# Kernel optimization log

Measured on AMD Instinct MI355X. Metric: run time of the kernel, lower is better.

## Reference

```python
"""Hybrid decoder trunk: DEPTH pre-norm residual layers, each with a parallel-head-group token mixer
(gated DeltaNet head group + LongNet-style dilated sliding-window attention head group with ALiBi)
followed by a gated MLP with a causal depthwise convolution, then a final RMSNorm.

Inputs:  x (BATCH, SEQ, D_MODEL) float32 plus per-layer parameters stacked on a leading DEPTH axis.
Output:  (BATCH, SEQ, D_MODEL).
"""
import math
import jax, jax.numpy as jnp
from jax import lax
import numpy as np

D_MODEL = 1024
BATCH = 8
SEQ = 4096
DEPTH = 2

GDN_HEADS = 4
GDN_HEAD_DIM = 128
GDN_WIDTH = GDN_HEADS * GDN_HEAD_DIM
CONV_WIDTH = 4
CHUNK = 64
SWA_HEADS = 8
SWA_HEAD_DIM = 64
SWA_WIDTH = SWA_HEADS * SWA_HEAD_DIM
DILATED_CONFIGS = ((128, 1), (512, 4), (2048, 16))
BAND_BLOCK = 128
MIX_WIDTH = GDN_WIDTH + SWA_WIDTH
IN_SIZES = (3 * GDN_WIDTH, GDN_WIDTH, GDN_HEADS, GDN_HEADS, SWA_WIDTH, SWA_WIDTH, SWA_WIDTH)
IN_COLS = sum(IN_SIZES)
IN_SPLITS = tuple(int(c) for c in np.cumsum(IN_SIZES)[:-1])
D_FF = 2816
FFN_CONV_WIDTH = 3
RMS_EPS = 1e-6
L2_EPS = 1e-6


def rmsnorm(x, gain):
    xf = x.astype(jnp.float32)
    y = xf * lax.rsqrt(jnp.mean(xf * xf, axis=-1, keepdims=True) + RMS_EPS)
    return (y * gain.astype(jnp.float32)).astype(x.dtype)


def l2norm(x):
    xf = x.astype(jnp.float32)
    return xf * lax.rsqrt(jnp.sum(xf * xf, axis=-1, keepdims=True) + L2_EPS)


def causal_dwconv(x, w):
    k_width = w.shape[0]
    s = x.shape[1]
    xp = jnp.pad(x, ((0, 0), (k_width - 1, 0), (0, 0)))
    return sum(xp[:, j:j + s] * w[j] for j in range(k_width))


def alibi_slopes(n_heads):
    return jnp.asarray(2.0 ** (-8.0 * np.arange(1, n_heads + 1) / n_heads), dtype=jnp.float32)


def chunk_gated_delta_rule(q, k, v, g, beta):
    '''S_t = a_t (I - b_t k_t k_t^T) S_{t-1} + b_t k_t v_t^T ;  o_t = S_t^T q_t  (chunked WY form).
    q, k: [B, H, S, Dk] (unit norm), v: [B, H, S, Dv], g: [B, H, S] log-decay, beta: [B, H, S].'''
    bn, h, s, dk = q.shape
    dv = v.shape[-1]
    n = s // CHUNK
    q = q * dk ** -0.5
    q = q.reshape(bn, h, n, CHUNK, dk)
    k = k.reshape(bn, h, n, CHUNK, dk)
    v = v.reshape(bn, h, n, CHUNK, dv)
    beta = beta.reshape(bn, h, n, CHUNK, 1)
    g = jnp.cumsum(g.reshape(bn, h, n, CHUNK), axis=-1)
    idx = jnp.arange(CHUNK)
    causal = idx[:, None] >= idx[None, :]
    strict = idx[:, None] > idx[None, :]
    decay = jnp.exp(jnp.where(causal, g[..., :, None] - g[..., None, :], -jnp.inf))
    k_beta = k * beta
    a = jnp.where(strict, jnp.einsum('bhnik,bhnjk->bhnij', k_beta, k) * decay, 0.0)
    rhs = jnp.concatenate([v * beta, k_beta * jnp.exp(g)[..., None]], axis=-1)
    sol = lax.linalg.triangular_solve(a, rhs, left_side=True, lower=True, unit_diagonal=True)
    u, w = sol[..., :dv], sol[..., dv:]
    a_qk = jnp.where(causal, jnp.einsum('bhnik,bhnjk->bhnij', q, k) * decay, 0.0)
    q_dec = q * jnp.exp(g)[..., None]
    g_last = g[..., -1:]
    k_dec = k * jnp.exp(g_last - g)[..., None]
    decay_last = jnp.exp(g_last[..., 0])

    def step(state, inp):
        qd, wc, uc, kd, aqk, dl = inp
        v_new = uc - jnp.einsum('bhik,bhkv->bhiv', wc, state)
        o = jnp.einsum('bhik,bhkv->bhiv', qd, state) + jnp.einsum('bhij,bhjv->bhiv', aqk, v_new)
        state = state * dl[..., None, None] + jnp.einsum('bhik,bhiv->bhkv', kd, v_new)
        return state, o

    xs = tuple(jnp.moveaxis(t, 2, 0) for t in (q_dec, w, u, k_dec, a_qk, decay_last))
    state0 = jnp.zeros((bn, h, dk, dv), jnp.float32)
    _, o = lax.scan(step, state0, xs)
    return jnp.moveaxis(o, 0, 2).reshape(bn, h, s, dv)


def gated_deltanet(qkv, z, b_logit, a_logit, conv_w, a_log, dt_bias, norm_gain):
    bn, s, _ = qkv.shape
    out_dtype = z.dtype
    qkv = jax.nn.silu(causal_dwconv(qkv, conv_w))
    q, k, v = jnp.split(qkv, 3, axis=-1)
    heads = lambda t: t.reshape(bn, s, GDN_HEADS, GDN_HEAD_DIM).transpose(0, 2, 1, 3)
    q = l2norm(heads(q))
    k = l2norm(heads(k))
    v = heads(v).astype(jnp.float32)
    beta = jax.nn.sigmoid(b_logit.astype(jnp.float32)).transpose(0, 2, 1)
    g = (-jnp.exp(a_log.astype(jnp.float32))
         * jax.nn.softplus(a_logit.astype(jnp.float32) + dt_bias.astype(jnp.float32))).transpose(0, 2, 1)
    o = chunk_gated_delta_rule(q, k, v, g, beta).transpose(0, 2, 1, 3)
    zf = z.reshape(bn, s, GDN_HEADS, GDN_HEAD_DIM).astype(jnp.float32)
    y = (o * lax.rsqrt(jnp.mean(o * o, axis=-1, keepdims=True) + RMS_EPS)
         * norm_gain.astype(jnp.float32) * jax.nn.silu(zf))
    return y.reshape(bn, s, GDN_WIDTH).astype(out_dtype)


def banded_causal_attention(q, k, v, n_back, step, slopes):
    '''Query l attends keys l - j, j = 0..n_back (n_back <= BAND_BLOCK), with ALiBi penalty on the
    true distance j*step. q, k, v: [N, H, L, Dh]. Returns output [N,H,L,Dh] and log-sum-exp [N,H,L].'''
    nb, h, l, dh = q.shape
    nblk = -(-l // BAND_BLOCK)
    lp = nblk * BAND_BLOCK
    qb = jnp.pad(q, ((0, 0), (0, 0), (0, lp - l), (0, 0))).reshape(nb, h, nblk, BAND_BLOCK, dh)

    def band(t):
        tp = jnp.pad(t, ((0, 0), (0, 0), (BAND_BLOCK, lp - l), (0, 0)))
        prev = tp[:, :, :lp].reshape(nb, h, nblk, BAND_BLOCK, dh)
        cur = tp[:, :, BAND_BLOCK:].reshape(nb, h, nblk, BAND_BLOCK, dh)
        return jnp.concatenate([prev, cur], axis=3)

    kb, vb = band(k), band(v)
    s = jnp.einsum('nhbqd,nhbkd->nhbqk', qb, kb).astype(jnp.float32) * dh ** -0.5
    qi = jnp.arange(BAND_BLOCK)[:, None]
    kj = jnp.arange(2 * BAND_BLOCK)[None, :]
    dist = qi + BAND_BLOCK - kj
    key_pos = (jnp.arange(nblk) * BAND_BLOCK - BAND_BLOCK)[:, None, None] + kj
    valid = (dist >= 0) & (dist <= n_back) & (key_pos >= 0)
    alibi = -slopes[:, None, None, None] * (dist * step).astype(jnp.float32)
    s = jnp.where(valid, s + alibi, -jnp.inf)
    m = jnp.max(s, axis=-1, keepdims=True)
    p = jnp.exp(s - m)
    den = jnp.sum(p, axis=-1, keepdims=True)
    o = jnp.einsum('nhbqk,nhbkd->nhbqd', p, vb.astype(jnp.float32)) / den
    lse = (m + jnp.log(den))[..., 0]
    return o.reshape(nb, h, lp, dh)[:, :, :l], lse.reshape(nb, h, lp)[:, :, :l]


def dilated_attention(q, k, v, slopes):
    bn, s, h, dh = q.shape
    outs, lses = [], []
    for window, dilation in DILATED_CONFIGS:
        l = s // dilation
        sub = lambda t: t.reshape(bn, l, dilation, h, dh).transpose(0, 2, 3, 1, 4).reshape(bn * dilation, h, l, dh)
        o, lse = banded_causal_attention(sub(q), sub(k), sub(v), window // dilation, dilation, slopes)
        outs.append(o.reshape(bn, dilation, h, l, dh).transpose(0, 3, 1, 2, 4).reshape(bn, s, h, dh))
        lses.append(lse.reshape(bn, dilation, h, l).transpose(0, 3, 1, 2).reshape(bn, s, h))
    weights = jax.nn.softmax(jnp.stack(lses), axis=0)
    return jnp.einsum('gbsh,gbshd->bshd', weights, jnp.stack(outs))


def setup_inputs(seed: int = 0) -> dict:
    key = jax.random.key(seed)
    ks = jax.random.split(key, 16)
    nrm = lambda kk, shape, fan_in: jax.random.normal(kk, shape, jnp.float32) * fan_in ** -0.5
    x = jax.random.normal(ks[0], (BATCH, SEQ, D_MODEL), jnp.float32)
    ln1 = 1.0 + 0.02 * jax.random.normal(ks[1], (DEPTH, D_MODEL), jnp.float32)
    w_in = nrm(ks[2], (DEPTH, D_MODEL, IN_COLS), D_MODEL)
    conv_qkv = nrm(ks[3], (DEPTH, CONV_WIDTH, 3 * GDN_WIDTH), CONV_WIDTH)
    a_log = jnp.log(jax.random.uniform(ks[4], (DEPTH, GDN_HEADS), jnp.float32, minval=1.0, maxval=16.0))
    dt = jnp.exp(jax.random.uniform(ks[5], (DEPTH, GDN_HEADS), jnp.float32,
                                    minval=math.log(1e-3), maxval=math.log(1e-1)))
    dt_bias = jnp.log(jnp.expm1(dt))
    gdn_norm = 1.0 + 0.02 * jax.random.normal(ks[6], (DEPTH, GDN_HEAD_DIM), jnp.float32)
    w_out = nrm(ks[7], (DEPTH, MIX_WIDTH, D_MODEL), MIX_WIDTH)
    ln2 = 1.0 + 0.02 * jax.random.normal(ks[8], (DEPTH, D_MODEL), jnp.float32)
    w_gate = nrm(ks[9], (DEPTH, D_MODEL, D_FF), D_MODEL)
    w_up = nrm(ks[10], (DEPTH, D_MODEL, D_FF), D_MODEL)
    ffn_conv = nrm(ks[11], (DEPTH, FFN_CONV_WIDTH, D_FF), FFN_CONV_WIDTH)
    w_down = nrm(ks[12], (DEPTH, D_FF, D_MODEL), D_FF)
    ln_f = 1.0 + 0.02 * jax.random.normal(ks[13], (D_MODEL,), jnp.float32)
    return {'x': x, 'ln1': ln1, 'w_in': w_in, 'conv_qkv': conv_qkv, 'a_log': a_log, 'dt_bias': dt_bias,
            'gdn_norm': gdn_norm, 'w_out': w_out, 'ln2': ln2, 'w_gate': w_gate, 'w_up': w_up,
            'ffn_conv': ffn_conv, 'w_down': w_down, 'ln_f': ln_f}


def reference(x, ln1, w_in, conv_qkv, a_log, dt_bias, gdn_norm, w_out, ln2, w_gate, w_up, ffn_conv, w_down, ln_f):
    bn, s, _ = x.shape
    slopes = alibi_slopes(SWA_HEADS)
    heads_b = lambda t: t.reshape(bn, s, SWA_HEADS, SWA_HEAD_DIM)
    for l in range(DEPTH):
        h = rmsnorm(x, ln1[l])
        proj = h @ w_in[l]
        qkv_a, z_a, b_a, a_a, q_b, k_b, v_b = jnp.split(proj, IN_SPLITS, axis=-1)
        y_a = gated_deltanet(qkv_a, z_a, b_a, a_a, conv_qkv[l], a_log[l], dt_bias[l], gdn_norm[l])
        y_b = dilated_attention(heads_b(q_b), heads_b(k_b), heads_b(v_b), slopes)
        y_b = y_b.reshape(bn, s, SWA_WIDTH).astype(x.dtype)
        x = x + jnp.concatenate([y_a, y_b], axis=-1) @ w_out[l]
        h = rmsnorm(x, ln2[l])
        gate = causal_dwconv(h @ w_gate[l], ffn_conv[l])
        x = x + (jax.nn.silu(gate) * (h @ w_up[l])) @ w_down[l]
    return rmsnorm(x, ln_f)
```

## Files before the change

kernel.hip:

```cpp
#include <hip/hip_runtime.h>
#include <hip/hip_cooperative_groups.h>
#include <cstdio>
#include <cstdint>
namespace cg = cooperative_groups;

namespace pg8 {
#define PG8_LAS __attribute__((address_space(3)))
typedef unsigned short bf16_t;
typedef short bf16x8 __attribute__((ext_vector_type(8)));
typedef float f32x4 __attribute__((ext_vector_type(4)));
typedef unsigned u32x4 __attribute__((ext_vector_type(4)));
constexpr int BM = 256, BK = 64, HALF = 128, HTB = HALF * BK * 2  , STAGE_BYTES = 8 * HTB, NXCD = 8;
#ifndef PG8_WGM
#define PG8_WGM 8
#endif
constexpr int WGM = PG8_WGM;

__host__ __device__ __forceinline__ int lds_byte(int r, int c) { const int st = (r >> 4) * 2 + (c >> 5), rr = r & 15, cc = c & 31, ob = rr * 64 + cc * 2; return st * 1024 + (ob ^ (((ob >> 9) & 1) << 5)); }
__host__ __device__ __forceinline__ void stage_rc(int b, int& R, int& C) { const int st = b / 1024, sb = b % 1024, swz = sb ^ (((sb >> 9) & 1) << 5); R = (st >> 1) * 16 + swz / 64; C = (st & 1) * 32 + (swz % 64) / 2; }
__host__ __device__ __forceinline__ int perm32(int rho) { const int n = rho >> 4, i = rho & 15; return 8 * (i >> 2) + 4 * n + (i & 3); }

struct Unit { int pm, pn; };
struct Gemm { const bf16_t* A; const bf16_t* Bt; int M, N, K; };

struct StaticOrder {
    int nM, nN, nwg, G, c;
    __host__ __device__ void init(int M, int N, int G_, int c_) { nM = M / BM; nN = N / BM; nwg = nM * nN; G = G_; c = c_; }
    __host__ __device__ bool next(int i, Unit& u) const {
        const long L = (long)i * G + c; if (L >= nwg) return false;
        int wgid = (int)L; { const int q = nwg / NXCD, r = nwg % NXCD, xcd = wgid % NXCD, off = wgid / NXCD; wgid = (xcd < r ? xcd * (q + 1) : r * (q + 1) + (xcd - r) * q) + off; }
        const int nig = WGM * nN, gid = wgid / nig, fm = gid * WGM, gsz = (nM - fm) < WGM ? (nM - fm) : WGM;
        u.pm = fm + ((wgid % nig) % gsz); u.pn = (wgid % nig) / gsz; return true;
    }
    __device__ __forceinline__ void a_ready(const Unit&) const {}
    __device__ __forceinline__ void done(const Unit&) const {}
};


typedef __bf16 bf16v2_t __attribute__((ext_vector_type(2)));
typedef float f32v2_t __attribute__((ext_vector_type(2)));
__device__ __forceinline__ unsigned cvt_pk_bf16(float lo, float hi) { const f32v2_t v = {lo, hi}; return __builtin_bit_cast(unsigned, __builtin_convertvector(v, bf16v2_t)); }
typedef unsigned u32x2 __attribute__((ext_vector_type(2)));
constexpr float RMS_EPS = 1e-6f;
constexpr int SIDE_OFF = 143360, SIDE_BYTES = 8192;

__device__ __forceinline__ float dpp_ror1(float v) { return __builtin_bit_cast(float, __builtin_amdgcn_update_dpp(0, __builtin_bit_cast(int, v), 0x121, 0xf, 0xf, false)); }
__device__ __forceinline__ float dpp_ror2(float v) { return __builtin_bit_cast(float, __builtin_amdgcn_update_dpp(0, __builtin_bit_cast(int, v), 0x122, 0xf, 0xf, false)); }
__device__ __forceinline__ f32x4 ror1v(f32x4 v) { return (f32x4){dpp_ror1(v[0]), dpp_ror1(v[1]), dpp_ror1(v[2]), dpp_ror1(v[3])}; }
__device__ __forceinline__ f32x4 ror2v(f32x4 v) { return (f32x4){dpp_ror2(v[0]), dpp_ror2(v[1]), dpp_ror2(v[2]), dpp_ror2(v[3])}; }
__device__ __forceinline__ float dpp_ror3(float v) { return __builtin_bit_cast(float, __builtin_amdgcn_update_dpp(0, __builtin_bit_cast(int, v), 0x123, 0xf, 0xf, false)); }
__device__ __forceinline__ f32x4 ror3v(f32x4 v) { return (f32x4){dpp_ror3(v[0]), dpp_ror3(v[1]), dpp_ror3(v[2]), dpp_ror3(v[3])}; }
template <int K> __device__ __forceinline__ float dpp_prev(float g, float gp) {
    const int o = __builtin_amdgcn_update_dpp(0, __builtin_bit_cast(int, gp), 0x120 + K, 0xf, 0xf, false);
    return __builtin_bit_cast(float, __builtin_amdgcn_update_dpp(o, __builtin_bit_cast(int, g), 0x110 + K, 0xf, 0xf, false));
}
template <int K> __device__ __forceinline__ f32x4 prevv(f32x4 g, f32x4 gp) { return (f32x4){dpp_prev<K>(g[0], gp[0]), dpp_prev<K>(g[1], gp[1]), dpp_prev<K>(g[2], gp[2]), dpp_prev<K>(g[3], gp[3])}; }
__device__ __forceinline__ float silu_f(float v) { return v * __builtin_amdgcn_rcpf(1.0f + __builtin_amdgcn_exp2f(-1.44269504089f * v)); }
struct EpiProj {
    static constexpr bool PERM = true, AFTER_DRAIN = false, IDEMPOTENT = false;
    bf16_t* O0; int ld0; bf16_t* O1; int ld1; int split_pn; const float* sumsq; const float* zgain; const PG8_LAS float* sidef;
    const float* cw  ; float* qfirst; float* qlast  ; PG8_LAS f32x4* xl  ;
    int skip;
    __device__ __forceinline__ void side(const Unit& u, PG8_LAS unsigned char* lds, int par, int wid, int lane_in) const {
        int lane = lane_in; asm volatile("" : "+v"(lane));
        if (wid == 0) __builtin_amdgcn_global_load_lds((const unsigned*)(sumsq + u.pm * BM + 4 * lane), (PG8_LAS unsigned*)(lds + SIDE_OFF + par * SIDE_BYTES), 16, 0, 0);
        if (wid == 1) __builtin_amdgcn_global_load_lds((const unsigned*)(zgain + 4 * (lane & 31)), (PG8_LAS unsigned*)(lds + SIDE_OFF + par * SIDE_BYTES + 1024), 16, 0, 0);
        if (wid >= 2 && wid < 6 && u.pn < split_pn) __builtin_amdgcn_global_load_lds((const unsigned*)(cw + (wid - 2) * 1536 + u.pn * BM + 4 * lane), (PG8_LAS unsigned*)(lds + SIDE_OFF + par * SIDE_BYTES + 2048 + (wid - 2) * 1024), 16, 0, 0);
    }
    __device__ __forceinline__ void operator()(f32x4 (&acc)[2][2][4][2], const Unit& u, int wr, int wc, int fr, int fq, int par) const {
        if (skip) {
#pragma unroll
            for (int ai = 0; ai < 2; ++ai)
#pragma unroll
                for (int bj = 0; bj < 2; ++bj)
#pragma unroll
                    for (int m = 0; m < 4; ++m) asm volatile("" :: "v"(acc[ai][bj][m][0]), "v"(acc[ai][bj][m][1]));
            return; }
        const int row0 = u.pm * BM + wr * 64 + fr; const PG8_LAS float* sf = sidef + par * (SIDE_BYTES / 4);
#pragma unroll
        for (int ai = 0; ai < 2; ++ai)
#pragma unroll
            for (int m = 0; m < 4; ++m) { const float rs = __builtin_amdgcn_rsqf(sf[wr * 64 + fr + ai * HALF + m * 16] * (1.0f / 1024.0f) + RMS_EPS);
#pragma unroll
                for (int bj = 0; bj < 2; ++bj)
#pragma unroll
                    for (int n = 0; n < 2; ++n) acc[ai][bj][m][n] = acc[ai][bj][m][n] * rs; }
        if (u.pn < split_pn) {
            const int wid = wr * 4 + wc, colt = u.pn * BM + wc * 32 + 8 * fq;
            if (fr >= 13) {
#pragma unroll
                for (int ai = 0; ai < 2; ++ai)
#pragma unroll
                    for (int bj = 0; bj < 2; ++bj)
#pragma unroll
                        for (int n = 0; n < 2; ++n) xl[wid * 96 + (((ai * 2 + bj) * 2 + n) * 4 + fq) * 3 + (fr - 13)] = acc[ai][bj][3][n]; }
            if (wr == 0 && fr < 3) {
#pragma unroll
                for (int bj = 0; bj < 2; ++bj)
#pragma unroll
                    for (int n = 0; n < 2; ++n) *(f32x4*)(qfirst + ((size_t)u.pm * 3 + fr) * 1536 + colt + bj * HALF + 4 * n) = acc[0][bj][0][n]; }
            if (wr == 1 && fr >= 13) {
#pragma unroll
                for (int bj = 0; bj < 2; ++bj)
#pragma unroll
                    for (int n = 0; n < 2; ++n) *(f32x4*)(qlast + ((size_t)u.pm * 3 + (fr - 13)) * 1536 + colt + bj * HALF + 4 * n) = acc[1][bj][3][n]; }
            asm volatile("s_waitcnt lgkmcnt(0)" ::: "memory"); __builtin_amdgcn_s_barrier(); asm volatile("" ::: "memory");
#pragma unroll
            for (int bj = 0; bj < 2; ++bj) { const int cl = bj * HALF + wc * 32 + 8 * fq;
                f32x4 w0[2], w1[2], w2[2], w3[2];
#pragma unroll
                for (int n = 0; n < 2; ++n) { w0[n] = *(const PG8_LAS f32x4*)(sf + 512 + cl + 4 * n); w1[n] = *(const PG8_LAS f32x4*)(sf + 768 + cl + 4 * n); w2[n] = *(const PG8_LAS f32x4*)(sf + 1024 + cl + 4 * n); w3[n] = *(const PG8_LAS f32x4*)(sf + 1280 + cl + 4 * n); }
#pragma unroll
                for (int ai = 0; ai < 2; ++ai) {
                    const int swid = (wr == 1) ? wc : (4 + wc), sai = (wr == 1) ? ai : 0;
                    f32x4 prev[2];
#pragma unroll
                    for (int n = 0; n < 2; ++n) { prev[n] = (f32x4){0.f, 0.f, 0.f, 0.f};
                        if (fr >= 13 && (wr == 1 || ai == 1)) prev[n] = xl[swid * 96 + (((sai * 2 + bj) * 2 + n) * 4 + fq) * 3 + (fr - 13)]; }
#pragma unroll
                    for (int m = 0; m < 4; ++m) { u32x4 w;
#pragma unroll
                        for (int n = 0; n < 2; ++n) { const f32x4 g = acc[ai][bj][m][n], gp = (m == 0) ? prev[n] : acc[ai][bj][m - 1][n];
                            const f32x4 p1 = prevv<1>(g, gp), p2 = prevv<2>(g, gp), p3 = prevv<3>(g, gp);
                            const f32x4 cv = w0[n] * p3 + w1[n] * p2 + w2[n] * p1 + w3[n] * g;
                            if (n == 0) { w.x = cvt_pk_bf16(silu_f(cv[0]), silu_f(cv[1])); w.y = cvt_pk_bf16(silu_f(cv[2]), silu_f(cv[3])); }
                            else { w.z = cvt_pk_bf16(silu_f(cv[0]), silu_f(cv[1])); w.w = cvt_pk_bf16(silu_f(cv[2]), silu_f(cv[3])); } }
                        *(u32x4*)(O0 + (size_t)(row0 + ai * HALF + m * 16) * ld0 + colt + bj * HALF) = w; }
                } }
            return;
        }
        const int col0 = (u.pn - split_pn) * BM + wc * 32 + 8 * fq;
        const bool zt = (u.pn == split_pn) || (u.pn == split_pn + 1);
        f32x4 zg[2][2];
#pragma unroll
        for (int bj = 0; bj < 2; ++bj)
#pragma unroll
            for (int n = 0; n < 2; ++n) zg[bj][n] = *(const PG8_LAS f32x4*)(sf + 256 + ((col0 + bj * HALF + 4 * n) & 127));
#pragma unroll
        for (int ai = 0; ai < 2; ++ai)
#pragma unroll
            for (int m = 0; m < 4; ++m) { bf16_t* rowp = O1 + (size_t)(row0 + ai * HALF + m * 16) * ld1 + col0;
#pragma unroll
                for (int bj = 0; bj < 2; ++bj) { f32x4 v0 = acc[ai][bj][m][0], v1 = acc[ai][bj][m][1];
                    if (zt) { v0 = (f32x4){silu_f(v0[0]), silu_f(v0[1]), silu_f(v0[2]), silu_f(v0[3])} * zg[bj][0]; v1 = (f32x4){silu_f(v1[0]), silu_f(v1[1]), silu_f(v1[2]), silu_f(v1[3])} * zg[bj][1]; }
                    u32x4 w; w.x = cvt_pk_bf16(v0[0], v0[1]); w.y = cvt_pk_bf16(v0[2], v0[3]); w.z = cvt_pk_bf16(v1[0], v1[1]); w.w = cvt_pk_bf16(v1[2], v1[3]);
                    *(u32x4*)(rowp + bj * HALF) = w; } }
    }
};
struct EpiNull {
    static constexpr bool PERM = true, AFTER_DRAIN = false, IDEMPOTENT = true;
    __device__ __forceinline__ void side(const Unit&, PG8_LAS unsigned char*, int, int, int) const {}
    __device__ __forceinline__ void operator()(f32x4 (&acc)[2][2][4][2], const Unit&, int, int, int, int, int) const {
#pragma unroll
        for (int ai = 0; ai < 2; ++ai)
#pragma unroll
            for (int bj = 0; bj < 2; ++bj)
#pragma unroll
                for (int m = 0; m < 4; ++m) { asm volatile("" :: "v"(acc[ai][bj][m][0]), "v"(acc[ai][bj][m][1])); }
    }
};
struct EpiResid {
    static constexpr bool PERM = false, AFTER_DRAIN = false, IDEMPOTENT = false;
    const float* xi; float* xo; bf16_t* xb; float* sumsq;
    __device__ __forceinline__ void side(const Unit&, PG8_LAS unsigned char*, int, int, int) const {}
    __device__ __forceinline__ void operator()(f32x4 (&acc)[2][2][4][2], const Unit& u, int wr, int wc, int fr, int fq, int par) const {
        const int row0 = u.pm * BM + wr * 64 + fr, col0 = u.pn * BM + wc * 32 + 4 * fq;
#pragma unroll
        for (int ai = 0; ai < 2; ++ai) {
            f32x4 r[4][2][2];
#pragma unroll
            for (int m = 0; m < 4; ++m) { const size_t off = (size_t)(row0 + ai * HALF + m * 16) * 1024 + col0;
#pragma unroll
                for (int bj = 0; bj < 2; ++bj)
#pragma unroll
                    for (int n = 0; n < 2; ++n) r[m][bj][n] = *(const f32x4*)(xi + off + bj * HALF + n * 16); }
            asm volatile("" ::: "memory");
#pragma unroll
            for (int m = 0; m < 4; ++m) { const int row = row0 + ai * HALF + m * 16; const size_t off = (size_t)row * 1024 + col0; float ss = 0.f;
#pragma unroll
                for (int bj = 0; bj < 2; ++bj)
#pragma unroll
                    for (int n = 0; n < 2; ++n) { const f32x4 o = r[m][bj][n] + acc[ai][bj][m][n];
                        *(f32x4*)(xo + off + bj * HALF + n * 16) = o; ss += (o[0] * o[0] + o[1] * o[1]) + (o[2] * o[2] + o[3] * o[3]);
                        u32x2 w; w.x = cvt_pk_bf16(o[0], o[1]); w.y = cvt_pk_bf16(o[2], o[3]); *(u32x2*)(xb + off + bj * HALF + n * 16) = w; }
                ss += __shfl_xor(ss, 16); ss += __shfl_xor(ss, 32);
                if (fq == 0) atomicAdd(sumsq + row, ss); }
        }
    }
};
struct EpiGateUp {
    static constexpr bool PERM = true, AFTER_DRAIN = false, IDEMPOTENT = false;
    bf16_t* act; const float* sumsq; const float* cw  ; float* hfirst; float* ufirst; float* hlast; PG8_LAS f32x4* xl  ; const PG8_LAS float* sidef;
    __device__ __forceinline__ void side(const Unit& u, PG8_LAS unsigned char* lds, int par, int wid, int lane_in) const {
        int lane = lane_in; asm volatile("" : "+v"(lane));
        if (wid == 0) __builtin_amdgcn_global_load_lds((const unsigned*)(sumsq + u.pm * BM + 4 * lane), (PG8_LAS unsigned*)(lds + SIDE_OFF + par * SIDE_BYTES), 16, 0, 0);
        if (wid == 1) __builtin_amdgcn_global_load_lds((const unsigned*)(cw + (lane >> 5) * 2816 + u.pn * 128 + 4 * (lane & 31)), (PG8_LAS unsigned*)(lds + SIDE_OFF + par * SIDE_BYTES + 1024), 16, 0, 0);
        if (wid == 2) __builtin_amdgcn_global_load_lds((const unsigned*)(cw + 2 * 2816 + u.pn * 128 + 4 * (lane & 31)), (PG8_LAS unsigned*)(lds + SIDE_OFF + par * SIDE_BYTES + 2048), 16, 0, 0);
    }
    __device__ __forceinline__ void operator()(f32x4 (&acc)[2][2][4][2], const Unit& u, int wr, int wc, int fr, int fq, int par) const {
        const int row0 = u.pm * BM + wr * 64 + fr, colf = u.pn * 128 + wc * 32 + 8 * fq;
        const int wid = wr * 4 + wc; const PG8_LAS float* sf = sidef + par * (SIDE_BYTES / 4);
#pragma unroll
        for (int ai = 0; ai < 2; ++ai)
#pragma unroll
            for (int m = 0; m < 4; ++m) { const float rs = __builtin_amdgcn_rsqf(sf[wr * 64 + fr + ai * HALF + m * 16] * (1.0f / 1024.0f) + RMS_EPS);
#pragma unroll
                for (int bj = 0; bj < 2; ++bj)
#pragma unroll
                    for (int n = 0; n < 2; ++n) acc[ai][bj][m][n] = acc[ai][bj][m][n] * rs; }
        if (fr >= 14) {
#pragma unroll
            for (int ai = 0; ai < 2; ++ai)
#pragma unroll
                for (int n = 0; n < 2; ++n) xl[wid * 64 + ((ai * 2 + n) * 4 + fq) * 2 + (fr - 14)] = acc[ai][0][3][n];
        }
        if (wr == 0 && fr < 2) {
#pragma unroll
            for (int n = 0; n < 2; ++n) { *(f32x4*)(hfirst + ((size_t)u.pm * 2 + fr) * 2816 + colf + 4 * n) = acc[0][0][0][n]; *(f32x4*)(ufirst + ((size_t)u.pm * 2 + fr) * 2816 + colf + 4 * n) = acc[0][1][0][n]; }
        }
        if (wr == 1 && fr >= 14) {
#pragma unroll
            for (int n = 0; n < 2; ++n) *(f32x4*)(hlast + ((size_t)u.pm * 2 + (fr - 14)) * 2816 + colf + 4 * n) = acc[1][0][3][n];
        }
        asm volatile("s_waitcnt lgkmcnt(0)" ::: "memory"); __builtin_amdgcn_s_barrier(); asm volatile("" ::: "memory");
        f32x4 w0[2], w1[2], w2[2];
#pragma unroll
        for (int n = 0; n < 2; ++n) { const int cl = wc * 32 + 8 * fq + 4 * n; w0[n] = *(const PG8_LAS f32x4*)(sf + 256 + cl); w1[n] = *(const PG8_LAS f32x4*)(sf + 384 + cl); w2[n] = *(const PG8_LAS f32x4*)(sf + 512 + cl); }
#pragma unroll
        for (int ai = 0; ai < 2; ++ai) {
            f32x4 prev[2];
            const int swid = (wr == 1) ? wc : (4 + wc), sai = (wr == 1) ? ai : 0;
#pragma unroll
            for (int n = 0; n < 2; ++n) { prev[n] = (f32x4){0.f, 0.f, 0.f, 0.f};
                if (fr >= 14 && (wr == 1 || ai == 1)) prev[n] = xl[swid * 64 + ((sai * 2 + n) * 4 + fq) * 2 + (fr - 14)]; }
#pragma unroll
            for (int m = 0; m < 4; ++m) { bf16_t* rowp = act + (size_t)(row0 + ai * HALF + m * 16) * 2816 + colf; u32x4 w;
#pragma unroll
                for (int n = 0; n < 2; ++n) { const f32x4 g = acc[ai][0][m][n], gp = (m == 0) ? prev[n] : acc[ai][0][m - 1][n];
                    const f32x4 p1 = prevv<1>(g, gp), p2 = prevv<2>(g, gp);
                    const f32x4 cv = w0[n] * p2 + w1[n] * p1 + w2[n] * g, up = acc[ai][1][m][n];
                    const float r0 = silu_f(cv[0]) * up[0], r1 = silu_f(cv[1]) * up[1], r2 = silu_f(cv[2]) * up[2], r3 = silu_f(cv[3]) * up[3];
                    if (n == 0) { w.x = cvt_pk_bf16(r0, r1); w.y = cvt_pk_bf16(r2, r3); } else { w.z = cvt_pk_bf16(r0, r1); w.w = cvt_pk_bf16(r2, r3); } }
                *(u32x4*)rowp = w; }
        }
    }
};

template <class Epi, class Sched, bool ALIGN_EPI = false, bool SP2 = false>
__device__ __forceinline__ void gemm_phase(PG8_LAS unsigned char* lds, const Gemm g, const Sched& S, const Epi& E, int tid_in) {
    int tid_o = tid_in; asm volatile("" : "+v"(tid_o));
    const int tid = tid_o, wid = __builtin_amdgcn_readfirstlane(tid >> 6), lane = tid & 63, wr = wid >> 2, wc = wid & 3, fr = lane & 15, fq = lane >> 4;
    const int K = g.K, nt = K / BK;
    unsigned voffA[2], voffB[2];
#pragma unroll
    for (int i = 0; i < 2; ++i) { int R, C; stage_rc(tid * 16 + i * 8192, R, C); const int Rb = Epi::PERM ? ((R & ~31) + perm32(R & 31)) : R;
        voffA[i] = (unsigned)(R * K + C) * 2u; voffB[i] = (unsigned)(Rb * K + C) * 2u; }
    const size_t kstep = (size_t)(BK * 2);
    const size_t hstep = (size_t)HALF * K * 2;
    const size_t tstep = 2 * hstep;
    const unsigned ldsw = (unsigned)wid * 1024u;
    const int aoff = lds_byte(wr * 64 + fr, fq * 8), boff = lds_byte(wc * 32 + fr, fq * 8);
#define PG8_SA(b, h) (((b) * 2 + (h)) * HTB)
#define PG8_SB(b, h) ((4 + (b) * 2 + (h)) * HTB)
#define PG8_STAGE(bufoff, gbase, voff) do { _Pragma("unroll") for (int _i = 0; _i < 2; ++_i) \
        __builtin_amdgcn_global_load_lds((const unsigned*)((const char*)(gbase) + (voff)[_i]), (PG8_LAS unsigned*)(lds + (bufoff) + ldsw + _i * 8192), 16, 0, 0); } while (0)
#define PG8_LDA(dst, b, h) do { _Pragma("unroll") for (int m = 0; m < 4; ++m) _Pragma("unroll") for (int k = 0; k < 2; ++k) dst[m][k] = *(const PG8_LAS bf16x8*)(lds + PG8_SA(b, h) + aoff + m * 2048 + k * 1024); } while (0)
#define PG8_LDB(dst, b, h) do { _Pragma("unroll") for (int n = 0; n < 2; ++n) _Pragma("unroll") for (int k = 0; k < 2; ++k) dst[n][k] = *(const PG8_LAS bf16x8*)(lds + PG8_SB(b, h) + boff + n * 2048 + k * 1024); } while (0)
#define PG8_MMA(ai, bj, At, Bt) do { __builtin_amdgcn_s_setprio(1); _Pragma("unroll") for (int m = 0; m < 4; ++m) _Pragma("unroll") for (int n = 0; n < 2; ++n) _Pragma("unroll") for (int k = 0; k < 2; ++k) \
        acc[ai][bj][m][n] = __builtin_amdgcn_mfma_f32_16x16x32_bf16(Bt[n][k], At[m][k], acc[ai][bj][m][n], 0, 0, 0); __builtin_amdgcn_s_setprio(0); } while (0)
#define PG8_WAIT_V(n) asm volatile("s_waitcnt vmcnt(" #n ")" ::: "memory")
#define PG8_WAIT_L(n) asm volatile("s_waitcnt lgkmcnt(" #n ")" ::: "memory")
#define PG8_BAR __builtin_amdgcn_s_barrier()
#define PG8_SCHED __builtin_amdgcn_sched_barrier(0)
    Unit cur, nxt; int ui = 0;
    if (!S.next(0, cur)) return;
    f32x4 acc[2][2][4][2];
#pragma unroll
    for (int a = 0; a < 2; ++a)
#pragma unroll
        for (int b = 0; b < 2; ++b)
#pragma unroll
            for (int m = 0; m < 4; ++m)
#pragma unroll
                for (int n = 0; n < 2; ++n) acc[a][b][m][n] = (f32x4){0.f, 0.f, 0.f, 0.f};
    bf16x8 At[4][2], B0[2][2], B1[2][2];
    const char* cA = (const char*)g.A + (size_t)cur.pm * tstep; const char* cB = (const char*)g.Bt + (size_t)cur.pn * tstep;
    S.a_ready(cur);
    E.side(cur, lds, 0, wid, lane);
    if constexpr (SP2) {
        PG8_STAGE(PG8_SB(0, 0), cB, voffB); PG8_STAGE(PG8_SB(0, 1), cB + hstep, voffB); PG8_STAGE(PG8_SA(0, 0), cA, voffA); PG8_STAGE(PG8_SA(0, 1), cA + hstep, voffA);
        if (wr == 1) PG8_BAR;
        PG8_WAIT_V(2); PG8_BAR;
        PG8_STAGE(PG8_SB(1, 0), cB + kstep, voffB); PG8_STAGE(PG8_SA(1, 0), cA + kstep, voffA); PG8_STAGE(PG8_SB(1, 1), cB + hstep + kstep, voffB);
        PG8_WAIT_V(6); PG8_BAR;
    } else {
        PG8_STAGE(PG8_SB(0, 0), cB, voffB); PG8_STAGE(PG8_SA(0, 0), cA, voffA); PG8_STAGE(PG8_SB(0, 1), cB + hstep, voffB); PG8_STAGE(PG8_SA(0, 1), cA + hstep, voffA);
        if (wr == 1) PG8_BAR;
        PG8_WAIT_V(4); PG8_BAR;
        PG8_STAGE(PG8_SB(1, 0), cB + kstep, voffB); PG8_STAGE(PG8_SA(1, 0), cA + kstep, voffA); PG8_STAGE(PG8_SB(1, 1), cB + hstep + kstep, voffB);
        PG8_WAIT_V(6); PG8_BAR;
    }
    for (;;) {
        const bool has_next = S.next(ui + 1, nxt);
        const char* nA = has_next ? (const char*)g.A + (size_t)nxt.pm * tstep : cA; const char* nB = has_next ? (const char*)g.Bt + (size_t)nxt.pn * tstep : cB;
        for (int t = 0; t < nt; t += 2) {
            const bool last = (t == nt - 2);
            const char* a1 = cA + (size_t)(t + 1) * kstep;
            const char* a2 = last ? nA : cA + (size_t)(t + 2) * kstep; const char* b2 = last ? nB : cB + (size_t)(t + 2) * kstep;
            const char* a3 = a2 + kstep; const char* b3 = b2 + kstep;
            if (last && has_next) S.a_ready(nxt);
            if constexpr (SP2) {
            PG8_LDB(B0, 0, 0); PG8_LDB(B1, 0, 1); PG8_SCHED; PG8_LDA(At, 0, 0); PG8_STAGE(PG8_SA(1, 1), a1 + hstep, voffA);
            PG8_WAIT_V(8); PG8_WAIT_L(0); PG8_BAR; PG8_MMA(0, 0, At, B0); PG8_MMA(0, 1, At, B1); PG8_BAR; PG8_SCHED;
            PG8_LDA(At, 0, 1); PG8_STAGE(PG8_SB(0, 0), b2, voffB); PG8_STAGE(PG8_SB(0, 1), b2 + hstep, voffB); PG8_STAGE(PG8_SA(0, 0), a2, voffA);
            PG8_WAIT_V(8); PG8_WAIT_L(0); PG8_BAR; PG8_MMA(1, 0, At, B0); PG8_MMA(1, 1, At, B1); PG8_BAR; PG8_SCHED;
            PG8_LDB(B0, 1, 0); PG8_LDB(B1, 1, 1); PG8_SCHED; PG8_LDA(At, 1, 0); PG8_STAGE(PG8_SA(0, 1), a2 + hstep, voffA);
            PG8_WAIT_V(8); PG8_WAIT_L(0); PG8_BAR; PG8_MMA(0, 0, At, B0); PG8_MMA(0, 1, At, B1); PG8_BAR; PG8_SCHED;
            PG8_LDA(At, 1, 1); PG8_STAGE(PG8_SB(1, 0), b3, voffB); PG8_STAGE(PG8_SB(1, 1), b3 + hstep, voffB); PG8_STAGE(PG8_SA(1, 0), a3, voffA);
            PG8_WAIT_V(8); PG8_WAIT_L(0); PG8_BAR; PG8_MMA(1, 0, At, B0); PG8_MMA(1, 1, At, B1); PG8_BAR; PG8_SCHED;
            } else {
            PG8_LDB(B0, 0, 0); PG8_SCHED; PG8_LDA(At, 0, 0); PG8_STAGE(PG8_SA(1, 1), a1 + hstep, voffA);
            PG8_WAIT_L(8); PG8_BAR; PG8_WAIT_L(0); PG8_MMA(0, 0, At, B0); PG8_BAR; PG8_SCHED;
            PG8_LDB(B1, 0, 1); PG8_STAGE(PG8_SB(0, 0), b2, voffB);
            PG8_BAR; PG8_WAIT_L(0); PG8_MMA(0, 1, At, B1); PG8_BAR;
            PG8_LDA(At, 0, 1); PG8_STAGE(PG8_SA(0, 0), a2, voffA);
            PG8_BAR; PG8_WAIT_L(0); PG8_MMA(1, 0, At, B0); PG8_BAR; PG8_SCHED;
            PG8_STAGE(PG8_SB(0, 1), b2 + hstep, voffB);
            PG8_WAIT_V(6); PG8_BAR; PG8_MMA(1, 1, At, B1); PG8_BAR;
            PG8_LDB(B0, 1, 0); PG8_SCHED; PG8_LDA(At, 1, 0); PG8_STAGE(PG8_SA(0, 1), a2 + hstep, voffA);
            PG8_WAIT_L(8); PG8_BAR; PG8_WAIT_L(0); PG8_MMA(0, 0, At, B0); PG8_BAR; PG8_SCHED;
            PG8_LDB(B1, 1, 1); PG8_STAGE(PG8_SB(1, 0), b3, voffB);
            PG8_BAR; PG8_WAIT_L(0); PG8_MMA(0, 1, At, B1); PG8_BAR;
            PG8_LDA(At, 1, 1); PG8_STAGE(PG8_SA(1, 0), a3, voffA);
            PG8_BAR; PG8_WAIT_L(0); PG8_MMA(1, 0, At, B0); PG8_BAR; PG8_SCHED;
            PG8_STAGE(PG8_SB(1, 1), b3 + hstep, voffB);
            PG8_WAIT_V(6); PG8_BAR; PG8_MMA(1, 1, At, B1); PG8_BAR;
            }
        }
        if constexpr (ALIGN_EPI) { if (wr == 0) PG8_BAR; }
        if constexpr (!Epi::AFTER_DRAIN) { E(acc, cur, wr, wc, fr, fq, ui & 1);
#ifdef PROBE_EPI_TWICE
            if constexpr (Epi::IDEMPOTENT) E(acc, cur, wr, wc, fr, fq, ui & 1);
#endif
            S.done(cur); }
        if (!has_next) break;
#pragma unroll
        for (int a = 0; a < 2; ++a)
#pragma unroll
            for (int b = 0; b < 2; ++b)
#pragma unroll
                for (int m = 0; m < 4; ++m)
#pragma unroll
                    for (int n = 0; n < 2; ++n) acc[a][b][m][n] = (f32x4){0.f, 0.f, 0.f, 0.f};
        cur = nxt; cA = nA; cB = nB; ++ui;
        E.side(cur, lds, ui & 1, wid, lane);
        if constexpr (ALIGN_EPI) { if (wr == 1) PG8_BAR; }
    }
    PG8_WAIT_V(0);
    if constexpr (!ALIGN_EPI) { if (wr == 0) PG8_BAR; }
    PG8_BAR;
    if constexpr (Epi::AFTER_DRAIN) { E.fused(acc, cur, wr, wc, fr, fq, lds, wid, lane); S.done(cur); }
#undef PG8_SA
#undef PG8_SB
#undef PG8_STAGE
#undef PG8_LDA
#undef PG8_LDB
#undef PG8_MMA
#undef PG8_WAIT_V
#undef PG8_WAIT_L
#undef PG8_BAR
#undef PG8_SCHED
}
}
#ifndef PG8_SP2
#define PG8_SP2 true
#endif
#ifndef MK_SPLIT
#define MK_SPLIT 0
#endif

constexpr int NWAVES = 8, NTHREADS = 512;
constexpr int DM = 1024, SEQ = 4096, NB = 8, T = NB * SEQ, INC = 3592, NIN = 3584, DFF = 2816, NGU = 2 * DFF, DEPTH = 2;
constexpr int NPHASE = 2 + 6 * DEPTH;
constexpr size_t MiB = 1u << 20;
constexpr size_t WS_CTL = 0, CTL_ZERO_BYTES = 2 * MiB;
constexpr size_t WS_SUMSQ = 1 * MiB;
constexpr size_t WS_WLOG = 2 * MiB;
constexpr size_t WS_BG = 3 * MiB;
constexpr size_t WS_HFIRST = 4 * MiB, WS_UFIRST = 7 * MiB, WS_HLAST = 10 * MiB;
constexpr size_t WS_WIN = 16 * MiB, WS_WOUT = 30 * MiB, WS_WGU = 34 * MiB, WS_WD = 56 * MiB;
constexpr size_t WS_XB = 68 * MiB;
constexpr size_t WS_REC0 = 68 * MiB;
constexpr size_t WS_PA = 132 * MiB;
constexpr size_t WS_PREST = 228 * MiB;
constexpr size_t WS_ACT = 132 * MiB;
constexpr size_t WS_REC1 = 356 * MiB;
constexpr size_t WS_Y = 437 * MiB;
constexpr size_t WS_QFIRST = 501 * MiB, WS_QLAST = 504 * MiB;
constexpr size_t WS_END = 507 * MiB;
constexpr int REC_BYTES_C = 73728, REC0_N = 910;
static_assert((size_t)REC0_N * REC_BYTES_C <= 64 * MiB && (size_t)(2048 - REC0_N) * REC_BYTES_C <= 81 * MiB, "record regions");
constexpr int CW_BAR = 4096;
constexpr int RING_OFF = 0, RING_BYTES = 131072;
constexpr int XL_OFF = RING_BYTES;
constexpr int LDS_BYTES = 163840;
constexpr int LDSCTL_OFF = LDS_BYTES - 1024, MISC_OFF = LDSCTL_OFF + 320;

#define GAS __attribute__((address_space(1)))
#define LAS __attribute__((address_space(3)))
typedef unsigned short bf16;
typedef unsigned v4u __attribute__((ext_vector_type(4)));
typedef unsigned v2u __attribute__((ext_vector_type(2)));
typedef float f32x4 __attribute__((ext_vector_type(4)));
typedef short bf16x8 __attribute__((ext_vector_type(8)));
#define LDS_WAIT() asm volatile("s_waitcnt lgkmcnt(0)" ::: "memory")
#define VM_WAIT() asm volatile("s_waitcnt vmcnt(0)" ::: "memory")
__device__ __forceinline__ unsigned f2bf(float f) { unsigned u = __builtin_bit_cast(unsigned, f); return (u + 0x7fffu + ((u >> 16) & 1u)) >> 16; }
__device__ __forceinline__ unsigned pk2(float lo, float hi) { return f2bf(lo) | (f2bf(hi) << 16); }
__device__ __forceinline__ float bf2f(bf16 b) { return __builtin_bit_cast(float, ((unsigned)b) << 16); }
__device__ __forceinline__ float bflo(unsigned w) { return __builtin_bit_cast(float, w << 16); }
__device__ __forceinline__ float bfhi(unsigned w) { return __builtin_bit_cast(float, w & 0xffff0000u); }

#define XB_TMO      128
#define XB_XCNT(j)  (256  + 64 * (j))
#define XB_XSUB(j)  (1280 + 64 * (j))
#define XB_XGEN(j)  (2304 + 64 * (j))
#define XB_TOP      3328
#define XB_TOPGEN   3392
#define XCD_BAR_WORDS 3456
#define XB_SPIN_CAP (1u << 22)
__device__ __forceinline__ unsigned xb_ld(unsigned* p)              { return __hip_atomic_load(p, __ATOMIC_RELAXED, __HIP_MEMORY_SCOPE_AGENT); }
__device__ __forceinline__ unsigned xb_add(unsigned* p, unsigned v) { return __hip_atomic_fetch_add(p, v, __ATOMIC_RELAXED, __HIP_MEMORY_SCOPE_AGENT); }
__device__ __forceinline__ unsigned xb_xcc_id() { return (unsigned)__builtin_amdgcn_s_getreg((3 << 11) | 20) & 0xFu; }
#define XB_SPIN(cond, bar) do { unsigned _sp = 0; while (cond) { __builtin_amdgcn_s_sleep(1); \
    if ((++_sp & 255u) == 0u) { if (xb_ld(&(bar)[XB_TMO])) break; if (_sp > XB_SPIN_CAP) { atomicAdd(&(bar)[XB_TMO], 1u); break; } } } } while (0)
struct XcdBarrier { unsigned* bar; unsigned x; volatile LAS unsigned* st; };
__device__ __forceinline__ XcdBarrier xcd_barrier_post(unsigned* bar, volatile LAS unsigned* st) {
    XcdBarrier b; b.bar = bar; b.x = xb_xcc_id(); b.st = st;
    if (threadIdx.x == 0) (void)xb_add(&bar[XB_XCNT(b.x)], 1u);
    return b;
}
__device__ __forceinline__ void xcd_barrier_complete(unsigned* bar, unsigned x, unsigned& nloc, unsigned& nx) {
    const unsigned G = gridDim.x * gridDim.y * gridDim.z;
    unsigned sum, cnt, mine, sp = 0u;
    for (;;) {
        sum = 0u; cnt = 0u; mine = 0u;
#pragma unroll
        for (unsigned j = 0; j < 16; ++j) { const unsigned c = xb_ld(&bar[XB_XCNT(j)]); sum += c; cnt += (c > 0u) ? 1u : 0u; mine = (j == x) ? c : mine; }
        if (sum == G) break;
        __builtin_amdgcn_s_sleep(1);
        if ((++sp & 255u) == 0u) { if (xb_ld(&bar[XB_TMO])) break; if (sp > XB_SPIN_CAP) { atomicAdd(&bar[XB_TMO], 1u); break; } }
    }
    nloc = mine > 0u ? mine : 1u; nx = cnt > 0u ? cnt : 1u;
}
__device__ __forceinline__ void xcd_census(const XcdBarrier& b) {
    if (b.st[0] == 0u && threadIdx.x < 64u) {
        const unsigned ln = threadIdx.x, G = gridDim.x * gridDim.y * gridDim.z; unsigned c = 0u, sum = 0u;
        for (unsigned sp = 0; sp < XB_SPIN_CAP; ++sp) {
            c = (ln < 16u) ? xb_ld(&b.bar[XB_XCNT(ln)]) : 0u; sum = c;
#pragma unroll
            for (int o = 1; o < 16; o <<= 1) sum += __shfl_xor(sum, o);
            sum = __shfl(sum, 0);
            if (sum == G) break;
            __builtin_amdgcn_s_sleep(1);
            if ((sp & 255u) == 255u && xb_ld(&b.bar[XB_TMO])) break;
        }
        if (sum != G && ln == 0u) atomicAdd(&b.bar[XB_TMO], 1u);
        const unsigned long long nz = __ballot(c > 0u); const unsigned mine = __shfl(c, (int)b.x);
        if (ln == 0u) { b.st[0] = mine > 0u ? mine : 1u; b.st[1] = nz ? (unsigned)__popcll(nz) : 1u; }
        asm volatile("s_waitcnt lgkmcnt(0)" ::: "memory");
    }
}
__device__ __forceinline__ void xcd_barrier(const XcdBarrier& b) {
    asm volatile("s_waitcnt vmcnt(0)" ::: "memory");
    __syncthreads();
    if (threadIdx.x == 0) {
        unsigned* bar = b.bar;
        __builtin_amdgcn_s_waitcnt(0);
        unsigned nloc = b.st[0], nx = b.st[1];
        if (nloc == 0u) { xcd_barrier_complete(bar, b.x, nloc, nx); b.st[0] = nloc; b.st[1] = nx; }
        const unsigned old = xb_add(&bar[XB_XSUB(b.x)], 1u);
        const unsigned gen = old / nloc;
        if (old + 1u == (gen + 1u) * nloc) {
            __builtin_amdgcn_fence(__ATOMIC_RELEASE, "agent");
            asm volatile("s_waitcnt vmcnt(0)" ::: "memory");
            const unsigned og = xb_add(&bar[XB_TOP], 1u);
            const unsigned tg = og / nx;
            if (og + 1u == (tg + 1u) * nx) xb_add(&bar[XB_TOPGEN], 1u);
            else XB_SPIN(xb_ld(&bar[XB_TOPGEN]) == tg, bar);
            __builtin_amdgcn_fence(__ATOMIC_ACQUIRE, "agent");
            xb_add(&bar[XB_XGEN(b.x)], 1u);
            asm volatile("s_waitcnt vmcnt(0)" ::: "memory");
        } else {
            XB_SPIN(xb_ld(&bar[XB_XGEN(b.x)]) == gen, bar);
            __builtin_amdgcn_fence(__ATOMIC_ACQUIRE, "agent");
            asm volatile("s_waitcnt vmcnt(0)" ::: "memory");
        }
    }
    __syncthreads();
}

struct Args { const float* in[14]; float* out; unsigned char* ws; int ph_lo, ph_hi; };
struct Frame {
    LAS unsigned char* lds;
    int tid, lane, wave, G, bid;
    const float *x, *ln1, *w_in, *conv_qkv, *a_log, *dt_bias, *gdn_norm, *w_out, *ln2, *w_gate, *w_up, *ffn_conv, *w_down, *ln_f;
    float* out; unsigned char* ws;
};
__device__ __forceinline__ float wave_sum(float v) {
#pragma unroll
    for (int o = 1; o < 64; o <<= 1) v += __shfl_xor(v, o);
    return v;
}
__device__ __forceinline__ float silu_acc(float v) { return v / (1.0f + __expf(-v)); }

template <bool GAIN>
__device__ __forceinline__ void p0_transpose_item(const float* W, int ldw, int c0, int k0, int K, bf16* WT, int r0, const float* gain, LAS float* scr, int lane) {
    f32x4 v[8]; float gv[8];
#pragma unroll
    for (int i = 0; i < 8; ++i) { const int kk = 8 * i + (lane >> 3); v[i] = *(const f32x4*)(W + (size_t)(k0 + kk) * ldw + c0 + 4 * (lane & 7)); gv[i] = GAIN ? gain[k0 + kk] : 1.f; }
#pragma unroll
    for (int i = 0; i < 8; ++i) { const int kk = 8 * i + (lane >> 3), cc = 4 * (lane & 7); const f32x4 x = GAIN ? v[i] * gv[i] : v[i];
        scr[kk * 33 + cc] = x.x; scr[kk * 33 + cc + 1] = x.y; scr[kk * 33 + cc + 2] = x.z; scr[kk * 33 + cc + 3] = x.w; }
    LDS_WAIT(); asm volatile("" ::: "memory");
    const int c = lane & 7;
#pragma unroll
    for (int j = 0; j < 4; ++j) { const int n = (lane >> 3) + 8 * j; const LAS float* s = scr + (8 * c) * 33 + n;
        v4u o; o.x = pk2(s[0 * 33], s[1 * 33]); o.y = pk2(s[2 * 33], s[3 * 33]); o.z = pk2(s[4 * 33], s[5 * 33]); o.w = pk2(s[6 * 33], s[7 * 33]);
        *(v4u*)(WT + (size_t)(r0 + n) * K + k0 + 8 * c) = o; }
    LDS_WAIT(); asm volatile("" ::: "memory");
}
__device__ __forceinline__ void phase_p0(Frame& F) {
    LAS float* scr = (LAS float*)(F.lds + RING_OFF + F.wave * 16384);
    const int gw = F.bid * NWAVES + F.wave, NGW = F.G * NWAVES;
    constexpr int KB = DM / 64, KBD = DFF / 64;
    constexpr int I_IN = KB * (NIN / 32), I_OUT = KB * (DM / 32), I_GU = KB * (NGU / 32), I_D = KBD * (DM / 32), I_L = I_IN + I_OUT + I_GU + I_D;
    for (int it = gw; it < DEPTH * I_L; it += NGW) {
        const int l = it / I_L; int r = it % I_L;
        if (r < I_IN) { const int kb = r / (NIN / 32), nb = r % (NIN / 32), r0 = 32 * nb, c0 = r0 + (r0 >= 2048 ? 8 : 0);
            p0_transpose_item<true>(F.w_in + (size_t)l * DM * INC, INC, c0, 64 * kb, DM, (bf16*)(F.ws + WS_WIN) + (size_t)l * NIN * DM, r0, F.ln1 + l * DM, scr, F.lane); continue; } r -= I_IN;
        if (r < I_OUT) { const int kb = r / (DM / 32), nb = r % (DM / 32);
            p0_transpose_item<false>(F.w_out + (size_t)l * DM * DM, DM, 32 * nb, 64 * kb, DM, (bf16*)(F.ws + WS_WOUT) + (size_t)l * DM * DM, 32 * nb, nullptr, scr, F.lane); continue; } r -= I_OUT;
        if (r < I_GU) { const int kb = r / (NGU / 32), nb = r % (NGU / 32), r0 = 32 * nb, pn = r0 >> 8, rr = r0 & 255;
            const float* W = (rr < 128) ? F.w_gate : F.w_up; const int c0 = 128 * pn + (rr & 127);
            p0_transpose_item<true>(W + (size_t)l * DM * DFF, DFF, c0, 64 * kb, DM, (bf16*)(F.ws + WS_WGU) + (size_t)l * NGU * DM, r0, F.ln2 + l * DM, scr, F.lane); continue; } r -= I_GU;
        { const int kb = r / (DM / 32), nb = r % (DM / 32);
            p0_transpose_item<false>(F.w_down + (size_t)l * DFF * DM, DM, 32 * nb, 64 * kb, DFF, (bf16*)(F.ws + WS_WD) + (size_t)l * DM * DFF, 32 * nb, nullptr, scr, F.lane); }
    }
    for (int i = F.bid * NTHREADS + F.tid; i < DEPTH * 8 * DM; i += F.G * NTHREADS) { const int l = i / (8 * DM), j = (i / DM) % 8, k = i % DM;
        ((bf16*)(F.ws + WS_WLOG))[i] = (bf16)f2bf(F.w_in[(size_t)l * DM * INC + (size_t)k * INC + 2048 + j] * F.ln1[l * DM + k]); }
    float* ss0 = (float*)(F.ws + WS_SUMSQ);
    for (int m0 = gw * 4; m0 < T; m0 += NGW * 4) {
        f32x4 v[4][4];
#pragma unroll
        for (int r = 0; r < 4; ++r) { const f32x4* xr = (const f32x4*)(F.x + (size_t)(m0 + r) * DM) + F.lane;
#pragma unroll
            for (int j = 0; j < 4; ++j) v[r][j] = xr[64 * j]; }
#pragma unroll
        for (int r = 0; r < 4; ++r) { float s = 0.f;
#pragma unroll
            for (int j = 0; j < 4; ++j) s += (v[r][j].x * v[r][j].x + v[r][j].y * v[r][j].y) + (v[r][j].z * v[r][j].z + v[r][j].w * v[r][j].w);
            s = wave_sum(s);
            unsigned long long* o8 = (unsigned long long*)((bf16*)(F.ws + WS_XB) + (size_t)(m0 + r) * DM) + F.lane;
#pragma unroll
            for (int j = 0; j < 4; ++j) o8[64 * j] = (unsigned long long)pk2(v[r][j].x, v[r][j].y) | ((unsigned long long)pk2(v[r][j].z, v[r][j].w) << 32);
            if (F.lane == 0) ss0[m0 + r] = s; }
    }
}
constexpr int R_AQ = 32768, R_KT = 40960, R_U = 57344, REC_BYTES = REC_BYTES_C, REC_LDS = 57344, QTR = 14336;
__device__ __forceinline__ constexpr int R_WNF(int f) { return 2048 * f; }
__device__ __forceinline__ constexpr int R_QDF(int f) { return 2048 * f + 1024; }
__device__ __forceinline__ unsigned char* rec_ptr(unsigned char* ws, int r) { return r < REC0_N ? ws + WS_REC0 + (size_t)r * REC_BYTES : ws + WS_REC1 + (size_t)(r - REC0_N) * REC_BYTES; }
constexpr int R_DL = R_AQ + 2048;
constexpr int PI_ST = 272, P_QB = 0, P_KB = 17408, P_RV = 34816, P_RK = 52224, P_AM = 69632, P_TT = 87040, P_TC = 104448, P_XT = 121856, P_YT = 124416, P_LG = 129024, P_GC = 131072, P_LP = 139264;
__device__ __forceinline__ int kperm(int s, int hh, int jj) { return 16 * s + 8 * (jj >> 2) + 4 * hh + (jj & 3); }
__device__ __forceinline__ float dpp_xor1(float v) { return __builtin_bit_cast(float, __builtin_amdgcn_update_dpp(0, __builtin_bit_cast(int, v), 0xB1, 0xf, 0xf, false)); }
typedef float f32x16 __attribute__((ext_vector_type(16)));
typedef short s16x4 __attribute__((ext_vector_type(4)));
#define MFMA32(a, b, c) __builtin_amdgcn_mfma_f32_32x32x16_bf16((a), (b), (c), 0, 0, 0)
__device__ __forceinline__ bf16x8 pack8(const f32x16& x, int s) {
    v4u o; o.x = pg8::cvt_pk_bf16(x[8 * s + 0], x[8 * s + 1]); o.y = pg8::cvt_pk_bf16(x[8 * s + 2], x[8 * s + 3]); o.z = pg8::cvt_pk_bf16(x[8 * s + 4], x[8 * s + 5]); o.w = pg8::cvt_pk_bf16(x[8 * s + 6], x[8 * s + 7]);
    return __builtin_bit_cast(bf16x8, o);
}
__device__ __forceinline__ bf16x8 cvt8(const f32x4 a, const f32x4 b) {
    v4u o; o.x = pg8::cvt_pk_bf16(a[0], a[1]); o.y = pg8::cvt_pk_bf16(a[2], a[3]); o.z = pg8::cvt_pk_bf16(b[0], b[1]); o.w = pg8::cvt_pk_bf16(b[2], b[3]); return __builtin_bit_cast(bf16x8, o);
}
__device__ __forceinline__ bf16x8 tr_frag(const LAS unsigned char* img, int r0, int rstep, int c0, int lane) {
    const LAS unsigned char* p = img + (r0 + ((lane & 15) >> 2)) * PI_ST + (c0 + 16 * ((lane >> 4) & 1) + 4 * (lane & 3)) * 2;
    const s16x4 lo = __builtin_amdgcn_ds_read_tr16_b64_v4i16((LAS s16x4*)p), hi = __builtin_amdgcn_ds_read_tr16_b64_v4i16((LAS s16x4*)(p + rstep * PI_ST));
    return (bf16x8){lo[0], lo[1], lo[2], lo[3], hi[0], hi[1], hi[2], hi[3]};
}
#ifndef DUP_RECORDS
#define DUP_RECORDS 0
#endif
__device__ __forceinline__ void st_wt16_raw(void* p, v4u v) { asm volatile("global_store_dwordx4 %0, %1, off sc1\n\ts_nop 1" :: "v"(p), "v"(v) : "memory"); }
__device__ __forceinline__ void st_wt16x(void* p, v4u v, long long dup) { st_wt16_raw(p, v); if (DUP_RECORDS && dup) st_wt16_raw((char*)p + dup, v); }
#define st_wt16(p, v) st_wt16x((p), (v), dupd)
__device__ __forceinline__ float wave_sum_dpp(float v) {
    v += __builtin_bit_cast(float, __builtin_amdgcn_update_dpp(0, __builtin_bit_cast(int, v), 0x111, 0xf, 0xf, true));
    v += __builtin_bit_cast(float, __builtin_amdgcn_update_dpp(0, __builtin_bit_cast(int, v), 0x112, 0xf, 0xf, true));
    v += __builtin_bit_cast(float, __builtin_amdgcn_update_dpp(0, __builtin_bit_cast(int, v), 0x114, 0xf, 0xf, true));
    v += __builtin_bit_cast(float, __builtin_amdgcn_update_dpp(0, __builtin_bit_cast(int, v), 0x118, 0xf, 0xf, true));
    v += __builtin_bit_cast(float, __builtin_amdgcn_update_dpp(0, __builtin_bit_cast(int, v), 0x142, 0xa, 0xf, false));
    v += __builtin_bit_cast(float, __builtin_amdgcn_update_dpp(0, __builtin_bit_cast(int, v), 0x143, 0xc, 0xf, false));
    return __builtin_bit_cast(float, __builtin_amdgcn_readlane(__builtin_bit_cast(int, v), 63));
}
__device__ __forceinline__ void logits_phase(Frame& F, int l, const float* sumsq) {
    LAS unsigned char* L = F.lds; LAS float* LP = (LAS float*)(L + P_LP);
    const bf16* xb = (const bf16*)(F.ws + WS_XB); const bf16* wlb = (const bf16*)(F.ws + WS_WLOG) + (size_t)l * 8 * DM; float* bg = (float*)(F.ws + WS_BG);
    const int lane = F.lane, wave = F.wave, tid = F.tid, hh = lane >> 5, c31 = lane & 31; const float L2E = 1.44269504089f;
    for (int t0 = F.bid * 64; t0 < T; t0 += F.G * 64) {
        {
            f32x16 C0, C1;
#pragma unroll
            for (int r = 0; r < 16; ++r) { C0[r] = 0.f; C1[r] = 0.f; }
            LAS unsigned char* ximg = L + wave * 17408;
            bf16x8 xr[16];
#pragma unroll
            for (int i = 0; i < 16; ++i) xr[i] = *(const bf16x8*)(xb + (size_t)(t0 + 4 * i + (lane >> 4)) * DM + 128 * wave + 8 * (lane & 15));
#pragma unroll
            for (int i = 0; i < 16; ++i) *(LAS bf16x8*)(ximg + (4 * i + (lane >> 4)) * 272 + 16 * (lane & 15)) = xr[i];
            const bf16* wp = wlb + (size_t)(c31 & 7) * DM + 128 * wave + 8 * hh;
#pragma unroll
            for (int ks = 0; ks < 8; ++ks) { const bf16x8 a0 = *(const LAS bf16x8*)(ximg + c31 * 272 + (16 * ks + 8 * hh) * 2), a1 = *(const LAS bf16x8*)(ximg + (32 + c31) * 272 + (16 * ks + 8 * hh) * 2);
                bf16x8 bw = *(const bf16x8*)(wp + 16 * ks); if (c31 >= 8) bw = (bf16x8){0, 0, 0, 0, 0, 0, 0, 0};
                C0 = MFMA32(a0, bw, C0); C1 = MFMA32(a1, bw, C1); }
            if (c31 < 8) {
#pragma unroll
                for (int r = 0; r < 16; ++r) { const int row = (r & 3) + 8 * (r >> 2) + 4 * hh; LP[(wave * 64 + row) * 8 + c31] = C0[r]; LP[(wave * 64 + 32 + row) * 8 + c31] = C1[r]; } }
        }
        LDS_WAIT(); __syncthreads();
        { const int tok = tid >> 3, j = tid & 7; float s = 0.f;
#pragma unroll
          for (int w = 0; w < 8; ++w) s += LP[(w * 64 + tok) * 8 + j];
          s *= __builtin_amdgcn_rsqf(sumsq[t0 + tok] * (1.0f / 1024.0f) + 1e-6f);
          if (j < 4) bg[(size_t)(t0 + tok) * 8 + j] = 1.0f / (1.0f + __expf(-s));
          else { const float xx = s + F.dt_bias[l * 4 + j - 4], e = __expf(fminf(xx, 20.f));
               const float sp = xx > 20.f ? xx : (e < 0.01f ? e * (1.0f - e * (0.5f - e * 0.33333333f)) : __logf(1.0f + e));
               bg[(size_t)(t0 + tok) * 8 + j] = -__expf(F.a_log[l * 4 + j - 4]) * sp * L2E; } }
        LDS_WAIT(); __syncthreads();
        __syncthreads();
    }
}
#ifndef PREP_STAGE
#define PREP_STAGE -1
#endif
#ifndef PREP_N
#define PREP_N 0
#endif
#define PREPREP(id) (1 + ((PREP_STAGE) == (id) ? (PREP_N) : 0))
constexpr int CW_RF = 16384;
__device__ __forceinline__ unsigned* gdn_prep_item(Frame& F, int l, const float* sumsq, int item, int fl, unsigned* pend) {
    LAS unsigned char* L = F.lds;
    LAS float* LG = (LAS float*)(L + P_LG); LAS float* GC = (LAS float*)(L + P_GC); LAS float* LP = (LAS float*)(L + P_LP);
    LAS float* AM = (LAS float*)(L + P_AM); LAS float* TT = (LAS float*)(L + P_TT); LAS float* TC = (LAS float*)(L + P_TC); LAS float* XT = (LAS float*)(L + P_XT); LAS float* YT = (LAS float*)(L + P_YT);
    const bf16* pa = (const bf16*)(F.ws + WS_PA); const bf16* xb = (const bf16*)(F.ws + WS_XB);
    const bf16* wlb = (const bf16*)(F.ws + WS_WLOG) + (size_t)l * 8 * DM;
    const float* cw = F.conv_qkv + (size_t)l * 4 * 1536;
    int lane_o = F.lane; asm volatile("" : "+v"(lane_o));
    const int lane = lane_o, wave = F.wave, tid = wave * 64 + lane, hh = lane >> 5, c31 = lane & 31;
    const float SCALE = 0.08838834764831845f, L2E = 1.44269504089f;
    {
        const int h = item & 3, b = (item >> 2) & 7, n = item >> 5, t0 = b * SEQ + n * 64;
        float betav, gcv;
        { const float* bgp = (const float*)(F.ws + WS_BG) + (size_t)(t0 + lane) * 8; betav = bgp[h]; float g = bgp[4 + h];
#pragma unroll
            for (int o = 1; o < 64; o <<= 1) { const float t = __shfl_up(g, o); if (lane >= o) g += t; }
            gcv = g; if (wave == 0) { LG[h * 64 + lane] = betav; GC[h * 64 + lane] = g; } }
        {
            unsigned char* rec = rec_ptr(F.ws, (b * 4 + h) * 64 + n);
            const long long dupd = (DUP_RECORDS && l == 0) ? (long long)((unsigned char*)F.out + (size_t)(((b * 4 + h) * 64 + n) % 1820) * REC_BYTES - rec) : 0ll;
            const LAS float* gc = GC + h * 64; const LAS float* beta = LG + h * 64;
            const float glast = __builtin_bit_cast(float, __builtin_amdgcn_readlane(__builtin_bit_cast(int, gcv), 63));
            for (int rp = 0; rp < PREPREP(1); ++rp) {
                unsigned rq[8], rk[8], rv[8];
#pragma unroll
                for (int r = 0; r < 8; ++r) { const bf16* p = pa + (size_t)(t0 + wave * 8 + r) * 1536 + h * 128 + 2 * lane; rq[r] = *(const unsigned*)p; rk[r] = *(const unsigned*)(p + 512); rv[r] = *(const unsigned*)(p + 1024); }
                #ifdef NO_SEAM_FIX
                const bool fixrows = false;
#else
                const bool fixrows = (wave == 0) && ((n & 3) == 0);
#endif
#pragma unroll
                for (int r = 0; r < 8; ++r) { const int i = wave * 8 + r;
                    float q0 = bflo(rq[r]), q1 = bfhi(rq[r]), k0 = bflo(rk[r]), k1 = bfhi(rk[r]), v0 = bflo(rv[r]), v1 = bfhi(rv[r]);
                    if (r < 3 && fixrows) {
                        const int pm = t0 >> 8; const bool halo = (pm & 15) != 0;
                        const float* qf = (const float*)(F.ws + WS_QFIRST) + (size_t)pm * 3 * 1536; const float* ql = (const float*)(F.ws + WS_QLAST) + (size_t)(halo ? pm - 1 : pm) * 3 * 1536;
                        float o[3][2];
#pragma unroll
                        for (int part = 0; part < 3; ++part)
#pragma unroll
                            for (int e = 0; e < 2; ++e) { const int c = part * 512 + h * 128 + 2 * lane + e; float s = 0.f;
#pragma unroll
                                for (int j = 0; j < 4; ++j) { const int idx = r - 3 + j;
                                    const float gval = (idx >= 0) ? qf[idx * 1536 + c] : (halo ? ql[(3 + idx) * 1536 + c] : 0.f);
                                    s += gval * cw[j * 1536 + c]; }
                                o[part][e] = pg8::silu_f(s); }
                        q0 = o[0][0]; q1 = o[0][1]; k0 = o[1][0]; k1 = o[1][1]; v0 = o[2][0]; v1 = o[2][1];
                    }
                    const float qn = __builtin_amdgcn_rsqf(wave_sum_dpp(q0 * q0 + q1 * q1) + 1e-6f), kn = __builtin_amdgcn_rsqf(wave_sum_dpp(k0 * k0 + k1 * k1) + 1e-6f);
                    q0 *= qn; q1 *= qn; k0 *= kn; k1 *= kn;
                    const float bi = __builtin_bit_cast(float, __builtin_amdgcn_readlane(__builtin_bit_cast(int, betav), i)), eg = __builtin_amdgcn_exp2f(__builtin_bit_cast(float, __builtin_amdgcn_readlane(__builtin_bit_cast(int, gcv), i)));
                    const int o2 = i * PI_ST + 4 * lane;
                    *(LAS unsigned*)(L + P_QB + o2) = pg8::cvt_pk_bf16(q0, q1); *(LAS unsigned*)(L + P_KB + o2) = pg8::cvt_pk_bf16(k0, k1);
                    *(LAS unsigned*)(L + P_RV + o2) = pg8::cvt_pk_bf16(bi * v0, bi * v1); *(LAS unsigned*)(L + P_RK + o2) = pg8::cvt_pk_bf16(bi * eg * k0, bi * eg * k1);
                }
            }
            VM_WAIT(); LDS_WAIT(); __syncthreads();
            if (pend && tid == 0) __hip_atomic_store(pend, 1u, __ATOMIC_RELAXED, __HIP_MEMORY_SCOPE_AGENT);
            for (int rp = 0; rp < PREPREP(2); ++rp)
            if (wave < 6) {
                const int blk = wave % 3, jt = (blk == 2) ? 1 : 0, it = (blk >= 1) ? 1 : 0;
                const bool isA = wave < 3;
                const LAS unsigned char* rimg = L + P_KB + (32 * jt + c31) * PI_ST + 16 * hh;
                const LAS unsigned char* cimg = L + (isA ? P_KB : P_QB) + (32 * it + c31) * PI_ST + 16 * hh;
                f32x16 C;
#pragma unroll
                for (int r = 0; r < 16; ++r) C[r] = 0.f;
#pragma unroll
                for (int ks = 0; ks < 8; ++ks) C = MFMA32(*(const LAS bf16x8*)(rimg + 32 * ks), *(const LAS bf16x8*)(cimg + 32 * ks), C);
                const int i = 32 * it + c31; const float gi = gc[i], bi = isA ? beta[i] : SCALE;
#pragma unroll
                for (int r = 0; r < 16; ++r) { const int j = 32 * jt + (r & 3) + 8 * (r >> 2) + 4 * hh; const bool ok = isA ? (i > j) : (i >= j);
                    C[r] = ok ? bi * C[r] * __builtin_amdgcn_exp2f(gi - gc[j]) : 0.f;
                    if (isA) AM[i * 68 + j] = C[r]; }
                if (!isA) {
#pragma unroll
                    for (int s = 0; s < 2; ++s) st_wt16(rec + R_AQ + ((it * 2 + jt) * 2 + s) * 1024 + lane * 16, __builtin_bit_cast(v4u, pack8(C, s))); }
            } else {
                LAS v4u* z = (LAS v4u*)(L + (wave == 6 ? P_TT : P_TC));
#pragma unroll
                for (int q = 0; q < 17; ++q) z[q * 64 + lane] = (v4u){0u, 0u, 0u, 0u};
                if (wave == 6 && lane == 0) __hip_atomic_store((float*)(rec + R_DL), __builtin_amdgcn_exp2f(glast), __ATOMIC_RELAXED, __HIP_MEMORY_SCOPE_AGENT);
            }
            LDS_WAIT(); __syncthreads();
            for (int rp = 0; rp < PREPREP(3); ++rp) {
            if (wave == 0) {
                const int pp = lane >> 4, c = lane & 15; const LAS float* Ab = AM + (16 * pp) * 68 + 16 * pp;
                float acc[16];
#pragma unroll
                for (int i = 0; i < 16; ++i) acc[i] = (i == c) ? 1.f : 0.f;
#pragma unroll
                for (int j = 0; j < 15; ++j) { const float sj = acc[j];
#pragma unroll
                    for (int i = j + 1; i < 16; ++i) acc[i] -= Ab[i * 68 + j] * sj; }
#pragma unroll
                for (int i = 0; i < 16; ++i) TT[(16 * pp + i) * 68 + 16 * pp + c] = acc[i];
#pragma unroll
                for (int q = 0; q < 4; ++q) *(LAS f32x4*)(TC + (16 * pp + c) * 68 + 16 * pp + 4 * q) = (f32x4){acc[4 * q], acc[4 * q + 1], acc[4 * q + 2], acc[4 * q + 3]};
            } else if (wave < 5) {
#pragma unroll 2
                for (int f = (wave - 1) * 4; f < (wave - 1) * 4 + 4; ++f) { const int s = f & 1, t = (f >> 1) & 3, mi = f >> 3, i = 32 * mi + c31; const float sc = SCALE * __builtin_amdgcn_exp2f(gc[i]);
                    const LAS unsigned char* p = L + P_QB + i * PI_ST + (32 * t + 16 * s + 4 * hh) * 2; const v2u lo = *(const LAS v2u*)p, hi = *(const LAS v2u*)(p + 16);
                    v4u o; o.x = pg8::cvt_pk_bf16(bflo(lo.x) * sc, bfhi(lo.x) * sc); o.y = pg8::cvt_pk_bf16(bflo(lo.y) * sc, bfhi(lo.y) * sc); o.z = pg8::cvt_pk_bf16(bflo(hi.x) * sc, bfhi(hi.x) * sc); o.w = pg8::cvt_pk_bf16(bflo(hi.y) * sc, bfhi(hi.y) * sc);
                    st_wt16(rec + R_QDF(f) + lane * 16, o); }
            } else {
                const int f0 = (wave == 5) ? 0 : (wave == 6 ? 5 : 10), f1 = (wave == 5) ? 5 : (wave == 6 ? 10 : 16);
                for (int f = f0; f < f1; ++f) { const int s = f & 1, mi = (f >> 1) & 1, t = f >> 2, i0 = 32 * mi + 16 * s + 4 * hh;
                    const bf16x8 v = tr_frag(L + P_KB, i0, 8, 32 * t, lane); const v4u vw = __builtin_bit_cast(v4u, v);
                    const f32x4 ga = *(const LAS f32x4*)(gc + i0), gb = *(const LAS f32x4*)(gc + i0 + 8);
                    v4u o; o.x = pg8::cvt_pk_bf16(bflo(vw.x) * __builtin_amdgcn_exp2f(glast - ga[0]), bfhi(vw.x) * __builtin_amdgcn_exp2f(glast - ga[1]));
                    o.y = pg8::cvt_pk_bf16(bflo(vw.y) * __builtin_amdgcn_exp2f(glast - ga[2]), bfhi(vw.y) * __builtin_amdgcn_exp2f(glast - ga[3]));
                    o.z = pg8::cvt_pk_bf16(bflo(vw.z) * __builtin_amdgcn_exp2f(glast - gb[0]), bfhi(vw.z) * __builtin_amdgcn_exp2f(glast - gb[1]));
                    o.w = pg8::cvt_pk_bf16(bflo(vw.w) * __builtin_amdgcn_exp2f(glast - gb[2]), bfhi(vw.w) * __builtin_amdgcn_exp2f(glast - gb[3]));
                    st_wt16(rec + R_KT + f * 1024 + lane * 16, o); }
            }
            LDS_WAIT(); __syncthreads();
            { const int pr = tid >> 8, i = (tid >> 4) & 15, c = tid & 15, p16 = 32 * pr + 16, q16 = 32 * pr;
              { const LAS float* ar = AM + (p16 + i) * 68 + q16; const LAS float* dc = TC + (q16 + c) * 68 + q16; float x = 0.f;
#pragma unroll
                for (int k4 = 0; k4 < 4; ++k4) { const f32x4 a = *(const LAS f32x4*)(ar + 4 * k4), d = *(const LAS f32x4*)(dc + 4 * k4); x += a[0] * d[0] + a[1] * d[1] + a[2] * d[2] + a[3] * d[3]; }
                XT[pr * 320 + c * 20 + i] = x; }
              LDS_WAIT(); __syncthreads();
              { const LAS float* dr = TT + (p16 + i) * 68 + p16; const LAS float* xc = XT + pr * 320 + c * 20; float t = 0.f;
#pragma unroll
                for (int k4 = 0; k4 < 4; ++k4) { const f32x4 a = *(const LAS f32x4*)(dr + 4 * k4), d = *(const LAS f32x4*)(xc + 4 * k4); t -= a[0] * d[0] + a[1] * d[1] + a[2] * d[2] + a[3] * d[3]; }
                TT[(p16 + i) * 68 + q16 + c] = t; TC[(q16 + c) * 68 + p16 + i] = t; }
              LDS_WAIT(); __syncthreads(); }
            { const int i = tid >> 4, c0 = 2 * (tid & 15);
              { const LAS float* ar = AM + (32 + i) * 68; const LAS float* t0 = TC + c0 * 68; const LAS float* t1 = t0 + 68; float y0 = 0.f, y1 = 0.f;
#pragma unroll
                for (int k4 = 0; k4 < 8; ++k4) { const f32x4 a = *(const LAS f32x4*)(ar + 4 * k4), d0 = *(const LAS f32x4*)(t0 + 4 * k4), d1 = *(const LAS f32x4*)(t1 + 4 * k4);
                    y0 += a[0] * d0[0] + a[1] * d0[1] + a[2] * d0[2] + a[3] * d0[3]; y1 += a[0] * d1[0] + a[1] * d1[1] + a[2] * d1[2] + a[3] * d1[3]; }
                YT[c0 * 36 + i] = y0; YT[(c0 + 1) * 36 + i] = y1; }
              LDS_WAIT(); __syncthreads();
              { const LAS float* tr = TT + (32 + i) * 68 + 32; const LAS float* y0p = YT + c0 * 36; const LAS float* y1p = y0p + 36; float r0 = 0.f, r1 = 0.f;
#pragma unroll
                for (int k4 = 0; k4 < 8; ++k4) { const f32x4 a = *(const LAS f32x4*)(tr + 4 * k4), d0 = *(const LAS f32x4*)(y0p + 4 * k4), d1 = *(const LAS f32x4*)(y1p + 4 * k4);
                    r0 -= a[0] * d0[0] + a[1] * d0[1] + a[2] * d0[2] + a[3] * d0[3]; r1 -= a[0] * d1[0] + a[1] * d1[1] + a[2] * d1[2] + a[3] * d1[3]; }
                TT[(32 + i) * 68 + c0] = r0; TT[(32 + i) * 68 + c0 + 1] = r1; }
              LDS_WAIT(); __syncthreads(); }
            }
            for (int rp = 0; rp < PREPREP(4); ++rp) {
            {
                const int mi = wave & 1, sl = wave >> 1;
                f32x16 C;
#pragma unroll
                for (int r = 0; r < 16; ++r) C[r] = 0.f;
#pragma unroll
                for (int ks = 0; ks < 4; ++ks) { const LAS float* tp = TT + (32 * mi + c31) * 68 + 16 * ks + 8 * hh;
                    C = MFMA32(cvt8(*(const LAS f32x4*)tp, *(const LAS f32x4*)(tp + 4)), tr_frag(L + P_RV, 16 * ks + 8 * hh, 4, 32 * sl, lane), C); }
                unsigned char* up = rec + R_U + ((sl * 2 + mi) * 64 + lane) * 32;
                st_wt16(up, __builtin_bit_cast(v4u, pack8(C, 0))); st_wt16(up + 16, __builtin_bit_cast(v4u, pack8(C, 1)));
            }
            {
                const int t = wave & 3, mi = wave >> 2;
                f32x16 C;
#pragma unroll
                for (int r = 0; r < 16; ++r) C[r] = 0.f;
#pragma unroll
                for (int ks = 0; ks < 4; ++ks) { const LAS float* tp = TT + (32 * mi + c31) * 68 + 16 * ks + 8 * hh;
                    C = MFMA32(tr_frag(L + P_RK, 16 * ks + 8 * hh, 4, 32 * t, lane), cvt8(*(const LAS f32x4*)tp, *(const LAS f32x4*)(tp + 4)), C); }
#pragma unroll
                for (int r = 0; r < 16; ++r) C[r] = -C[r];
#pragma unroll
                for (int s = 0; s < 2; ++s) st_wt16(rec + R_WNF((mi * 4 + t) * 2 + s) + lane * 16, __builtin_bit_cast(v4u, pack8(C, s)));
            }
            }
            LDS_WAIT(); __syncthreads();
        }
        return (unsigned*)(F.ws + WS_CTL) + CW_RF + ((fl * 8 + b) * 4 + h) * 64 + n;
    }
}

constexpr int SC_OX = 8 * QTR, OXS = 136, OX_BYTES = 64 * OXS * 2;
__device__ __forceinline__ void gdn_out_rows(Frame& F, const LAS unsigned char* ox, int pw, int l, int h, size_t tok0, const v4u (&z)[2][4]) {
    const int lane = F.lane, q = lane & 3; bf16* y = (bf16*)(F.ws + WS_Y);
#pragma unroll
    for (int ps = 0; ps < 2; ++ps) { const int i = 32 * pw + 16 * ps + (lane >> 2);
        const LAS v4u* src = (const LAS v4u*)(ox + i * (OXS * 2) + q * 64); v4u o4[4]; float ss = 0.f;
#pragma unroll
        for (int k = 0; k < 4; ++k) { o4[k] = src[k];
            const float a0 = bflo(o4[k].x), a1 = bfhi(o4[k].x), a2 = bflo(o4[k].y), a3 = bfhi(o4[k].y), a4 = bflo(o4[k].z), a5 = bfhi(o4[k].z), a6 = bflo(o4[k].w), a7 = bfhi(o4[k].w);
            ss += (a0 * a0 + a1 * a1) + (a2 * a2 + a3 * a3) + (a4 * a4 + a5 * a5) + (a6 * a6 + a7 * a7); }
        ss += __shfl_xor(ss, 1); ss += __shfl_xor(ss, 2);
        const float rs = __builtin_amdgcn_rsqf(ss * (1.0f / 128.0f) + 1e-6f);
        bf16* yp = y + (tok0 + i) * 1024 + h * 128 + q * 32;
#pragma unroll
        for (int k = 0; k < 4; ++k) { const unsigned ow[4] = {o4[k].x, o4[k].y, o4[k].z, o4[k].w}; const unsigned zw[4] = {z[ps][k].x, z[ps][k].y, z[ps][k].z, z[ps][k].w}; unsigned rw[4];
#pragma unroll
            for (int e = 0; e < 4; ++e) rw[e] = pg8::cvt_pk_bf16(bflo(ow[e]) * rs * bflo(zw[e]), bfhi(ow[e]) * rs * bfhi(zw[e]));
            v4u r; r.x = rw[0]; r.y = rw[1]; r.z = rw[2]; r.w = rw[3]; *(v4u*)(yp + 8 * k) = r; }
    }
}
__device__ __forceinline__ void scan_wait_group(Frame& F, int l, int bh, int g) {
    unsigned* fp = (unsigned*)(F.ws + WS_CTL) + CW_RF + (l * 32 + bh) * 64 + g * 8 + (F.lane & 7);
    for (unsigned sp = 0; sp < (1u << 22); ++sp) { const unsigned v = __hip_atomic_load(fp, __ATOMIC_RELAXED, __HIP_MEMORY_SCOPE_AGENT); if (__ballot(v == 0u) == 0ull) break; __builtin_amdgcn_s_sleep(2); }
    __builtin_amdgcn_fence(__ATOMIC_ACQUIRE, "agent"); asm volatile("s_waitcnt vmcnt(0)" ::: "memory");
}
__device__ __forceinline__ void phase_gdn_scan(Frame& F, int l, int fl) {
    if (F.bid >= 32) return;
    const int b = F.bid >> 2, h = F.bid & 3, wave = F.wave, lane = F.lane;
    if (wave == 4) scan_wait_group(F, fl, b * 4 + h, 0);
    __syncthreads();
    const int rec0 = (b * 4 + h) * 64;
    const size_t tok00 = (size_t)b * SEQ;
    if (wave >= 6) {
        const int pw = wave - 6, q = lane & 3; const bf16* prest = (const bf16*)(F.ws + WS_PREST);
        v4u zc[2][4], zn[2][4];
#pragma unroll
        for (int ps = 0; ps < 2; ++ps)
#pragma unroll
            for (int k = 0; k < 4; ++k) zc[ps][k] = (v4u){0u, 0u, 0u, 0u};
        __syncthreads();
        for (int n = 0; n < 64; ++n) {
#pragma unroll
            for (int ps = 0; ps < 2; ++ps) { const v4u* zp = (const v4u*)(prest + (tok00 + n * 64 + 32 * pw + 16 * ps + (lane >> 2)) * 2048 + h * 128 + q * 32);
#pragma unroll
                for (int k = 0; k < 4; ++k) zn[ps][k] = zp[k]; }
            if (n >= 1) gdn_out_rows(F, F.lds + SC_OX + ((n - 1) & 1) * OX_BYTES, pw, l, h, tok00 + (n - 1) * 64, zc);
            LDS_WAIT(); __syncthreads(); __syncthreads(); __syncthreads(); __syncthreads();
#pragma unroll
            for (int ps = 0; ps < 2; ++ps)
#pragma unroll
                for (int k = 0; k < 4; ++k) zc[ps][k] = zn[ps][k];
        }
        gdn_out_rows(F, F.lds + SC_OX + (63 & 1) * OX_BYTES, pw, l, h, tok00 + 63 * 64, zc);
    } else if (wave >= 4) {
        const int lw = wave - 4;
        auto issue = [&](int G) {
            const unsigned char* src = rec_ptr(F.ws, rec0 + (G >> 2)) + (G & 3) * QTR + lw * 7168 + lane * 16; LAS unsigned char* dst = F.lds + (G & 7) * QTR + lw * 7168;
#pragma unroll
            for (int i = 0; i < 7; ++i) __builtin_amdgcn_global_load_lds((const unsigned*)(src + i * 1024), (LAS unsigned*)(dst + i * 1024), 16, 0, 0);
        };
        for (int G = 0; G < 7; ++G) issue(G);
        asm volatile("s_waitcnt vmcnt(42)" ::: "memory"); __builtin_amdgcn_s_barrier(); asm volatile("" ::: "memory");
        for (int G = 0; G < 256; ++G) {
            if (G + 7 < 256) issue(G + 7);
            if (lw == 0 && ((G + 12) & 31) == 0 && G + 12 < 256) scan_wait_group(F, fl, b * 4 + h, (G + 12) >> 5);
            const int left = 255 - G;
            if (left >= 7) asm volatile("s_waitcnt vmcnt(42)" ::: "memory");
            else if (left == 6) asm volatile("s_waitcnt vmcnt(35)" ::: "memory"); else if (left == 5) asm volatile("s_waitcnt vmcnt(28)" ::: "memory");
            else if (left == 4) asm volatile("s_waitcnt vmcnt(21)" ::: "memory"); else if (left == 3) asm volatile("s_waitcnt vmcnt(14)" ::: "memory");
            else if (left == 2) asm volatile("s_waitcnt vmcnt(7)" ::: "memory"); else asm volatile("s_waitcnt vmcnt(0)" ::: "memory");
            __builtin_amdgcn_s_barrier(); asm volatile("" ::: "memory");
        }
    } else {
        const int sl = wave, hh = lane >> 5, col = lane & 31;
        f32x16 S[4]; bf16x8 Sb[4][2];
#pragma unroll
        for (int t = 0; t < 4; ++t) {
#pragma unroll
            for (int r = 0; r < 16; ++r) S[t][r] = 0.f;
            Sb[t][0] = (bf16x8){0, 0, 0, 0, 0, 0, 0, 0}; Sb[t][1] = Sb[t][0]; }
        v4u Uc[2][2], Un[2][2];
#pragma unroll
        for (int mi = 0; mi < 2; ++mi) { const v4u* up = (const v4u*)(rec_ptr(F.ws, rec0) + R_U + ((sl * 2 + mi) * 64 + lane) * 32); Uc[mi][0] = up[0]; Uc[mi][1] = up[1]; }
        __syncthreads();
        for (int n = 0; n < 64; ++n) {
#define FRAG(fr) (*(const LAS bf16x8*)(F.lds + (((4 * n + (fr) / 14) & 7) * QTR) + ((fr) % 14) * 1024 + lane * 16))
            f32x16 Vp[2], O[2];
#pragma unroll
            for (int mi = 0; mi < 2; ++mi) {
#pragma unroll
                for (int g2 = 0; g2 < 2; ++g2) { const v4u u = Uc[mi][g2];
                    Vp[mi][8 * g2 + 0] = bflo(u.x); Vp[mi][8 * g2 + 1] = bfhi(u.x); Vp[mi][8 * g2 + 2] = bflo(u.y); Vp[mi][8 * g2 + 3] = bfhi(u.y);
                    Vp[mi][8 * g2 + 4] = bflo(u.z); Vp[mi][8 * g2 + 5] = bfhi(u.z); Vp[mi][8 * g2 + 6] = bflo(u.w); Vp[mi][8 * g2 + 7] = bfhi(u.w); }
#pragma unroll
                for (int r = 0; r < 16; ++r) O[mi][r] = 0.f; }
            if (n + 1 < 64) {
#pragma unroll
                for (int mi = 0; mi < 2; ++mi) { const v4u* up = (const v4u*)(rec_ptr(F.ws, rec0 + n + 1) + R_U + ((sl * 2 + mi) * 64 + lane) * 32); Un[mi][0] = up[0]; Un[mi][1] = up[1]; } }
#pragma unroll
            for (int pf = 0; pf < 16; ++pf) { const int mi = pf >> 3, t = (pf >> 1) & 3, s = pf & 1;
                const bf16x8 aw = FRAG(2 * pf), aq = FRAG(2 * pf + 1);
                Vp[mi] = MFMA32(aw, Sb[t][s], Vp[mi]); O[mi] = MFMA32(aq, Sb[t][s], O[mi]);
                if (pf == 6 || pf == 13) { LDS_WAIT(); __syncthreads(); } }
            bf16x8 Vb[2][2];
#pragma unroll
            for (int mi = 0; mi < 2; ++mi) { Vb[mi][0] = pack8(Vp[mi], 0); Vb[mi][1] = pack8(Vp[mi], 1); }
#pragma unroll
            for (int mo = 0; mo < 2; ++mo)
#pragma unroll
                for (int mi = 0; mi <= mo; ++mi)
#pragma unroll
                    for (int s = 0; s < 2; ++s) { const bf16x8 a = FRAG(32 + (mo * 2 + mi) * 2 + s); O[mo] = MFMA32(a, Vb[mi][s], O[mo]); }
            const float dl = *(const LAS float*)(F.lds + (((4 * n + 2) & 7) * QTR) + (34 - 28) * 1024);
#pragma unroll
            for (int t = 0; t < 4; ++t) {
#pragma unroll
                for (int r = 0; r < 16; ++r) S[t][r] *= dl;
#pragma unroll
                for (int mi = 0; mi < 2; ++mi)
#pragma unroll
                    for (int s = 0; s < 2; ++s) { const int kf = (t * 2 + mi) * 2 + s; const bf16x8 a = FRAG(40 + kf); S[t] = MFMA32(a, Vb[mi][s], S[t]);
                        if (kf == 1) { LDS_WAIT(); __syncthreads(); } }
                Sb[t][0] = pack8(S[t], 0); Sb[t][1] = pack8(S[t], 1); }
#undef FRAG
            LAS bf16* ox = (LAS bf16*)(F.lds + SC_OX + (n & 1) * OX_BYTES);
#pragma unroll
            for (int mo = 0; mo < 2; ++mo)
#pragma unroll
                for (int r = 0; r < 16; ++r) ox[(32 * mo + (r & 3) + 8 * (r >> 2) + 4 * hh) * OXS + 32 * sl + col] = (bf16)(pg8::cvt_pk_bf16(O[mo][r], 0.f) & 0xffffu);
            LDS_WAIT(); __syncthreads();
#pragma unroll
            for (int mi = 0; mi < 2; ++mi) { Uc[mi][0] = Un[mi][0]; Uc[mi][1] = Un[mi][1]; }
        }
    }
}
constexpr int AT_OS = 0, AT_OSTRIDE = 136, AT_M = 512 * AT_OSTRIDE, AT_L = AT_M + 2048, AT_V = AT_L + 2048, AT_VROW = 144, AT_VBYTES = 32 * AT_VROW, AT_BC = AT_V + 16 * AT_VBYTES;
#ifndef MIX_REP_PREP
#define MIX_REP_PREP 0
#endif
#ifndef MIX_DENSE_MODE
#define MIX_DENSE_MODE 0
#endif
#ifndef MIX_DENSE_NOBAR
#define MIX_DENSE_NOBAR false
#endif
#ifndef MIX_DENSE_LO
#define MIX_DENSE_LO 0
#endif
#ifndef MIX_DENSE_HI
#define MIX_DENSE_HI 3
#endif
#ifndef MIX_REP_ATTN
#define MIX_REP_ATTN 0
#endif
constexpr int CW_ATTN = 8192;

template <int MODE = 0>
__device__ __forceinline__ void attn_qtile(Frame& F, int cfg, int d, int rr, int i0, int b, int h, int P0, float c2, int nd, int nrr, int ni0) {
#ifdef ATTN_NO_OPAQUE
    const int lane = F.lane, qi = lane & 31, hh = lane >> 5;
#else
    int lane_o = F.lane; asm volatile("" : "+v"(lane_o));
    const int lane = lane_o, qi = lane & 31, hh = lane >> 5;
#endif
    const bf16* prest = (const bf16*)(F.ws + WS_PREST);
    const size_t tokb = (size_t)b * SEQ;
    const int qpos = (i0 + qi) * d + rr;
    bf16x8 Qf[4];
    {
        LAS unsigned char* qimg = F.lds + AT_V + F.wave * 2 * AT_VBYTES;
#pragma unroll
        for (int i = 0; i < 4; ++i) { const int qrow = (lane >> 3) + 8 * i;
            *(LAS bf16x8*)(qimg + qrow * AT_VROW + 16 * (lane & 7)) = *(const bf16x8*)(prest + (tokb + (size_t)((i0 + qrow) * d + rr)) * 2048 + 512 + h * 64 + 8 * (lane & 7)); }
#pragma unroll
        for (int ks = 0; ks < 4; ++ks) Qf[ks] = *(const LAS bf16x8*)(qimg + qi * AT_VROW + (16 * ks + 8 * hh) * 2);
    }
    float m = -1e30f, lsum = 0.f; f32x16 OT[2];
#pragma unroll
    for (int r = 0; r < 16; ++r) { OT[0][r] = 0.f; OT[1][r] = 0.f; }
    const int base = i0 - 128, kt_lo = base < 0 ? (-base) >> 5 : 0;
    const float c1 = 0.125f * 1.44269504089f;
    LAS unsigned char* vb0 = F.lds + AT_V + F.wave * 2 * AT_VBYTES;
    bf16x8 KB3[3][4]; v4u VB3[3][4];
#define AT_KT(q) (4 - (q))
#define AT_LOADK(q) do { const int kk_ = AT_KT(q) < kt_lo ? kt_lo : AT_KT(q); \
        _Pragma("unroll") for (int i = 0; i < 4; ++i) { const int key_ = (lane >> 3) + 8 * i; \
            KB3[(q) % 3][i] = *(const bf16x8*)(prest + (tokb + (size_t)((base + 32 * kk_ + key_) * d + rr)) * 2048 + 1024 + h * 64 + 8 * (lane & 7)); } } while (0)
#define AT_LOADV(q) do { const int kk_ = AT_KT(q) < kt_lo ? kt_lo : AT_KT(q); \
        _Pragma("unroll") for (int i = 0; i < 4; ++i) { const int key_ = (lane >> 3) + 8 * i; \
            VB3[(q) % 3][i] = *(const v4u*)(prest + (tokb + (size_t)((base + 32 * kk_ + key_) * d + rr)) * 2048 + 1536 + h * 64 + 8 * (lane & 7)); } } while (0)
#define AT_QK(q, dst) do { _Pragma("unroll") for (int r = 0; r < 16; ++r) dst[r] = 0.f; \
        _Pragma("unroll") for (int i = 0; i < 4; ++i) *(LAS bf16x8*)(vb0 + ((lane >> 3) + 8 * i) * AT_VROW + 16 * (lane & 7)) = KB3[(q) % 3][i]; \
        if (MODE < 3) { _Pragma("unroll") for (int ks = 0; ks < 4; ++ks) dst = MFMA32(*(const LAS bf16x8*)(vb0 + qi * AT_VROW + (16 * ks + 8 * hh) * 2), Qf[ks], dst); } \
        else { _Pragma("unroll") for (int ks = 0; ks < 4; ++ks) asm volatile("" :: "v"(KB3[(q) % 3][ks])); } } while (0)
#define AT_SOFTPV(q, ST) do { \
        if (MODE >= 2) { _Pragma("unroll") for (int i = 0; i < 4; ++i) asm volatile("" :: "v"(VB3[(q) % 3][i])); if (MODE == 2) { _Pragma("unroll") for (int r = 0; r < 16; ++r) OT[0][r] += ST[r]; } break; } \
        LAS unsigned char* vb = vb0 + AT_VBYTES; \
        _Pragma("unroll") for (int i = 0; i < 4; ++i) *(LAS v4u*)(vb + ((lane >> 3) + 8 * i) * AT_VROW + 16 * (lane & 7)) = VB3[(q) % 3][i]; \
        const float hh4_ = (AT_KT(q) >= kt_lo) ? hh4 : -INFINITY; \
        float mx_[4] = {-INFINITY, -INFINITY, -INFINITY, -INFINITY}; \
        _Pragma("unroll") for (int r = 0; r < 16; ++r) { const int rowoff = (r & 3) + 8 * (r >> 2); \
            float t = __builtin_fmaf(ST[r], c1c2, hh4_) + (float)(32 * AT_KT(q) + rowoff); \
            if (AT_KT(q) == 0) t = (rowoff + 4 * hh >= qi) ? t : -INFINITY; \
            if (AT_KT(q) == 4) t = (rowoff + 4 * hh <= qi) ? t : -INFINITY; \
            ST[r] = t; mx_[r & 3] = fmaxf(mx_[r & 3], t); } \
        f32x16 P_; \
        if (MODE == 1) { _Pragma("unroll") for (int r = 0; r < 16; ++r) P_[r] = ST[r]; } else \
        if ((q) == 0) { float tmax = fmaxf(fmaxf(mx_[0], mx_[1]), fmaxf(mx_[2], mx_[3])); tmax = fmaxf(tmax, __shfl_xor(tmax, 32)); m = tmax; nm = -c2 * m; \
            _Pragma("unroll") for (int r = 0; r < 16; ++r) P_[r] = __builtin_amdgcn_exp2f(__builtin_fmaf(ST[r], c2, nm)); } \
        else { \
            _Pragma("unroll") for (int r = 0; r < 16; ++r) P_[r] = __builtin_amdgcn_exp2f(__builtin_fmaf(ST[r], c2, nm)); \
            float tmax = fmaxf(fmaxf(mx_[0], mx_[1]), fmaxf(mx_[2], mx_[3])); tmax = fmaxf(tmax, __shfl_xor(tmax, 32)); \
            if (__ballot(tmax > m + thr) != 0ull) { const float mnew = fmaxf(m, tmax), corr = __builtin_amdgcn_exp2f(c2 * (m - mnew)); m = mnew; nm = -c2 * m; lsum *= corr; \
                _Pragma("unroll") for (int r = 0; r < 16; ++r) { OT[0][r] *= corr; OT[1][r] *= corr; P_[r] = __builtin_amdgcn_exp2f(__builtin_fmaf(ST[r], c2, nm)); } } } \
        float ps_[4] = {0.f, 0.f, 0.f, 0.f}; \
        _Pragma("unroll") for (int r = 0; r < 16; ++r) ps_[r & 3] += P_[r]; \
        lsum += (ps_[0] + ps_[1]) + (ps_[2] + ps_[3]); \
        const bf16x8 Pb0 = pack8(P_, 0), Pb1 = pack8(P_, 1); \
        _Pragma("unroll") for (int dvt = 0; dvt < 2; ++dvt) \
            _Pragma("unroll") for (int s = 0; s < 2; ++s) { \
                const int col = 32 * dvt + 16 * ((lane >> 4) & 1) + 4 * (lane & 3), key0 = 16 * s + 4 * hh + ((lane & 15) >> 2); \
                const s16x4 lo = __builtin_amdgcn_ds_read_tr16_b64_v4i16((LAS s16x4*)(vb + key0 * AT_VROW + col * 2)); \
                const s16x4 hi = __builtin_amdgcn_ds_read_tr16_b64_v4i16((LAS s16x4*)(vb + (key0 + 8) * AT_VROW + col * 2)); \
                const bf16x8 vt = {lo[0], lo[1], lo[2], lo[3], hi[0], hi[1], hi[2], hi[3]}; \
                OT[dvt] = MFMA32(vt, s == 0 ? Pb0 : Pb1, OT[dvt]); } } while (0)
    const float hh4 = (float)(4 * hh), c1c2 = c1 / c2, thr = 8.0f / c2; float nm = 0.f;
    f32x16 SA, SB;
    AT_LOADK(0); AT_LOADK(1); AT_LOADV(0); AT_LOADK(2); AT_LOADV(1);
#define AT_OK(q) (MODE != 0 || AT_KT(q) >= kt_lo)
    AT_QK(0, SA);
    if (AT_OK(1)) AT_QK(1, SB); AT_LOADK(3); AT_LOADV(2); AT_SOFTPV(0, SA);
    if (AT_OK(2)) AT_QK(2, SA); AT_LOADK(4); AT_LOADV(3); if (AT_OK(1)) AT_SOFTPV(1, SB);
    if (AT_OK(3)) AT_QK(3, SB);              AT_LOADV(4); if (AT_OK(2)) AT_SOFTPV(2, SA);
    if (AT_OK(4)) AT_QK(4, SA);                           if (AT_OK(3)) AT_SOFTPV(3, SB);
                                                          if (AT_OK(4)) AT_SOFTPV(4, SA);
#undef AT_OK
#undef AT_KT
#undef AT_LOADK
#undef AT_LOADV
#undef AT_QK
#undef AT_SOFTPV
    m = c2 * (m - (float)(qi + 128));
    const float ltot = lsum + __shfl_xor(lsum, 32);
    const int slot = qpos - P0;
    LAS float* Ms = (LAS float*)(F.lds + AT_M); LAS float* Ls = (LAS float*)(F.lds + AT_L);
    LAS unsigned char* os = F.lds + AT_OS + slot * AT_OSTRIDE;
    if (cfg == 0) {
        if (hh == 0) { Ms[slot] = m; Ls[slot] = ltot; }
#pragma unroll
        for (int dvt = 0; dvt < 2; ++dvt)
#pragma unroll
            for (int g = 0; g < 4; ++g) { v2u w; w.x = pg8::cvt_pk_bf16(OT[dvt][4 * g], OT[dvt][4 * g + 1]); w.y = pg8::cvt_pk_bf16(OT[dvt][4 * g + 2], OT[dvt][4 * g + 3]);
                *(LAS v2u*)(os + (32 * dvt + 8 * g + 4 * hh) * 2) = w; }
    } else {
        const float m0 = Ms[slot], l0 = Ls[slot], mn = fmaxf(m, m0), a = __builtin_amdgcn_exp2f(m - mn), b0 = __builtin_amdgcn_exp2f(m0 - mn), ln = ltot * a + l0 * b0;
        const float inv = (cfg == 2) ? 1.0f / ln : 1.0f;
#pragma unroll
        for (int dvt = 0; dvt < 2; ++dvt)
#pragma unroll
            for (int g = 0; g < 4; ++g) { const int dv0 = 32 * dvt + 8 * g + 4 * hh; const v2u o = *(const LAS v2u*)(os + dv0 * 2);
                const float e0 = (OT[dvt][4 * g] * a + bflo(o.x) * b0) * inv, e1 = (OT[dvt][4 * g + 1] * a + bfhi(o.x) * b0) * inv,
                            e2 = (OT[dvt][4 * g + 2] * a + bflo(o.y) * b0) * inv, e3 = (OT[dvt][4 * g + 3] * a + bfhi(o.y) * b0) * inv;
                v2u w; w.x = pg8::cvt_pk_bf16(e0, e1); w.y = pg8::cvt_pk_bf16(e2, e3);
                if (cfg == 2) *(LAS v2u*)(vb0 + qi * AT_VROW + dv0 * 2) = w; else *(LAS v2u*)(os + dv0 * 2) = w; }
        if (cfg == 1 && hh == 0) { Ms[slot] = mn; Ls[slot] = ln; }
        if (cfg == 2) {
#pragma unroll
            for (int i = 0; i < 4; ++i) { const int row = (lane >> 3) + 8 * i;
                *(v4u*)((bf16*)(F.ws + WS_Y) + (tokb + (size_t)((i0 + row) * d + rr)) * 1024 + 512 + h * 64 + 8 * (lane & 7)) = *(const LAS v4u*)(vb0 + row * AT_VROW + 16 * (lane & 7)); } }
    }
}
template <int CFG, bool NOBAR = false, int MODE = 0>
__device__ __forceinline__ void attn_cfg(Frame& F, int b, int h, int P0, float slope_l2e) {
    constexpr int d = (CFG == 0) ? 16 : (CFG == 1 ? 4 : 1);
#pragma unroll 1
    for (int tt = 0; tt < 2; ++tt) { const int Tq = 2 * F.wave + tt;
        const int rr = (CFG == 0) ? Tq : (CFG == 1 ? (Tq >> 2) : 0), t = (CFG == 0) ? 0 : (CFG == 1 ? (Tq & 3) : Tq);
        attn_qtile<MODE>(F, CFG, d, rr, P0 / d + 32 * t, b, h, P0, slope_l2e * (float)d, 0, 0, 0); }
    if (!NOBAR) { LDS_WAIT(); __syncthreads(); }
}
template <int CFG_LO = 0, int CFG_HI = 3, bool NOBAR = false, int MODE = 0>
__device__ __forceinline__ void attn_item(Frame& F, unsigned item) {
    const int b = item >> 6, h = (item >> 3) & 7, P0 = (int)(item & 7) * 512;
    const float slope_l2e = exp2f(-(float)(h + 1)) * 1.44269504089f;
    if (CFG_LO <= 0 && 0 < CFG_HI) attn_cfg<0, NOBAR, MODE>(F, b, h, P0, slope_l2e);
    if (CFG_LO <= 1 && 1 < CFG_HI) attn_cfg<1, NOBAR, MODE>(F, b, h, P0, slope_l2e);
    if (CFG_LO <= 2 && 2 < CFG_HI) attn_cfg<2, NOBAR, MODE>(F, b, h, P0, slope_l2e);
}
__device__ __forceinline__ void phase_mixer(Frame& F, int l, const float* sumsq, int qslot) {
    phase_gdn_scan(F, l, qslot);
    unsigned* ctr = (unsigned*)(F.ws + WS_CTL) + CW_ATTN + 64 * qslot;
    volatile LAS unsigned* bc = (volatile LAS unsigned*)(F.lds + LDSCTL_OFF + 64);
    unsigned* pend = nullptr;
    __syncthreads();
    if (F.tid == 0) bc[0] = atomicAdd(ctr, 1u);
    for (int it = 0;; ++it) {
        __syncthreads();
        const unsigned item = bc[it & 1];
        unsigned nxt = 0u; if (F.tid == 0 && item < 2560u) nxt = atomicAdd(ctr, 1u);
        if (item >= 2560u) break;
#ifdef MIX_TAIL_PREP
        const bool is_prep = item >= 2048u || (item & 3u) != 3u; const unsigned sub = is_prep ? (item >= 2048u ? item - 512u : (item >> 2) * 3u + (item & 3u)) : (item >> 2);
#else
        const bool is_prep = item < 2048u; const unsigned sub = is_prep ? item : item - 2048u;
#endif
        if (is_prep) { for (int rp = 0; rp < 1 + MIX_REP_PREP; ++rp) pend = gdn_prep_item(F, l, sumsq, (int)sub, qslot, pend); }
        else { if (pend) { VM_WAIT(); __syncthreads(); if (F.tid == 0) __hip_atomic_store(pend, 1u, __ATOMIC_RELAXED, __HIP_MEMORY_SCOPE_AGENT); pend = nullptr; }
               for (int rp = 0; rp < 1 + MIX_REP_ATTN; ++rp) attn_item(F, sub); }
        if (F.tid == 0) bc[(it + 1) & 1] = nxt;
    }
    if (pend) { VM_WAIT(); __syncthreads(); if (F.tid == 0) __hip_atomic_store(pend, 1u, __ATOMIC_RELAXED, __HIP_MEMORY_SCOPE_AGENT); }
#ifdef MIX_DENSE_ATTN
    for (int dr = 0; dr < MIX_DENSE_ATTN; ++dr) { unsigned* c2 = ctr + 16 + 8 * dr;
      for (;;) { __syncthreads(); if (F.tid == 0) bc[0] = atomicAdd(c2, 1u); __syncthreads(); const unsigned item = bc[0]; if (item >= 512u) break; attn_item<MIX_DENSE_LO, MIX_DENSE_HI, MIX_DENSE_NOBAR, MIX_DENSE_MODE>(F, item); } }
#endif
}
__device__ __forceinline__ void phase_fixup(Frame& F, int l) {
    const float* hf = (const float*)(F.ws + WS_HFIRST); const float* uf = (const float*)(F.ws + WS_UFIRST); const float* hl = (const float*)(F.ws + WS_HLAST);
    const float* cw = F.ffn_conv + (size_t)l * 3 * DFF; bf16* act = (bf16*)(F.ws + WS_ACT);
    constexpr int NE = 128 * 2 * DFF; const int stride = F.G * NTHREADS;
    for (int i0 = F.bid * NTHREADS + F.tid; i0 < NE; i0 += 6 * stride) {
    float g0[6], g1[6], gm1[6], gm2[6], u0[6], w0[6], w1[6], w2[6];
#pragma unroll
    for (int q = 0; q < 6; ++q) { const int i = i0 + q * stride; const bool ok = i < NE; const int ii = ok ? i : 0;
        const int pm = ii / (2 * DFF), r = (ii / DFF) & 1, c = ii % DFF; const bool halo = (pm % 16) != 0; const int pmm = halo ? pm - 1 : pm;
        g0[q] = hf[((size_t)pm * 2 + 0) * DFF + c]; g1[q] = hf[((size_t)pm * 2 + 1) * DFF + c];
        gm1[q] = hl[((size_t)pmm * 2 + 1) * DFF + c]; gm2[q] = hl[((size_t)pmm * 2 + 0) * DFF + c]; if (!halo) { gm1[q] = 0.f; gm2[q] = 0.f; }
        u0[q] = uf[((size_t)pm * 2 + r) * DFF + c]; w0[q] = cw[c]; w1[q] = cw[DFF + c]; w2[q] = cw[2 * DFF + c]; }
    asm volatile("" ::: "memory");
#pragma unroll
    for (int q = 0; q < 6; ++q) { const int i = i0 + q * stride; if (i < NE) { const int pm = i / (2 * DFF), r = (i / DFF) & 1, c = i % DFF;
        const float cv = (r == 0) ? (w0[q] * gm2[q] + w1[q] * gm1[q] + w2[q] * g0[q]) : (w0[q] * gm1[q] + w1[q] * g0[q] + w2[q] * g1[q]);
        act[(size_t)(pm * 256 + r) * DFF + c] = (bf16)f2bf(silu_acc(cv) * u0[q]); } }
    }
}
__device__ __forceinline__ void fixup_panel(Frame& F, int l, int pm) {
    const float* hf = (const float*)(F.ws + WS_HFIRST); const float* uf = (const float*)(F.ws + WS_UFIRST); const float* hl = (const float*)(F.ws + WS_HLAST);
    const float* cw = F.ffn_conv + (size_t)l * 3 * DFF; bf16* act = (bf16*)(F.ws + WS_ACT);
    const bool halo = (pm % 16) != 0; const int pmm = halo ? pm - 1 : pm;
#pragma unroll 1
    for (int q0 = 0; q0 < 11; q0 += 6) {
        float g0[6], g1[6], gm1[6], gm2[6], u0[6], w0[6], w1[6], w2[6];
#pragma unroll
        for (int q = 0; q < 6; ++q) { const int i = F.tid + (q0 + q < 11 ? q0 + q : 10) * NTHREADS; const int r = i / DFF, c = i % DFF;
            g0[q] = hf[((size_t)pm * 2 + 0) * DFF + c]; g1[q] = hf[((size_t)pm * 2 + 1) * DFF + c];
            gm1[q] = hl[((size_t)pmm * 2 + 1) * DFF + c]; gm2[q] = hl[((size_t)pmm * 2 + 0) * DFF + c]; if (!halo) { gm1[q] = 0.f; gm2[q] = 0.f; }
            u0[q] = uf[((size_t)pm * 2 + r) * DFF + c]; w0[q] = cw[c]; w1[q] = cw[DFF + c]; w2[q] = cw[2 * DFF + c]; }
        asm volatile("" ::: "memory");
#pragma unroll
        for (int q = 0; q < 6; ++q) if (q0 + q < 11) { const int i = F.tid + (q0 + q) * NTHREADS; const int r = i / DFF, c = i % DFF;
            const float cv = (r == 0) ? (w0[q] * gm2[q] + w1[q] * gm1[q] + w2[q] * g0[q]) : (w0[q] * gm1[q] + w1[q] * g0[q] + w2[q] * g1[q]);
            act[(size_t)(pm * 256 + r) * DFF + c] = (bf16)f2bf(silu_acc(cv) * u0[q]); }
    }
}
static_assert(11 * NTHREADS == 2 * DFF, "fixup_panel covers 2 x DFF elements with 11 per thread");
__device__ __forceinline__ void phase_final(Frame& F, const float* sumsq) {
    const int gw = F.bid * NWAVES + F.wave, NGW = F.G * NWAVES;
    const f32x4* g4 = (const f32x4*)F.ln_f + F.lane;
    f32x4 g[4];
#pragma unroll
    for (int j = 0; j < 4; ++j) g[j] = g4[64 * j];
    for (int m0 = gw * 4; m0 < T; m0 += NGW * 4) {
        f32x4 v[4][4]; float rs[4];
#pragma unroll
        for (int r = 0; r < 4; ++r) { const f32x4* xr = (const f32x4*)(F.out + (size_t)(m0 + r) * DM) + F.lane; rs[r] = __builtin_amdgcn_rsqf(sumsq[m0 + r] * (1.0f / 1024.0f) + 1e-6f);
#pragma unroll
            for (int j = 0; j < 4; ++j) v[r][j] = xr[64 * j]; }
#pragma unroll
        for (int r = 0; r < 4; ++r) { f32x4* xr = (f32x4*)(F.out + (size_t)(m0 + r) * DM) + F.lane;
#pragma unroll
            for (int j = 0; j < 4; ++j) xr[64 * j] = v[r][j] * rs[r] * g[j]; }
    }
}

__global__ void __launch_bounds__(NTHREADS, 2) mk_fwd(Args args) {
    extern __shared__ __attribute__((aligned(16))) unsigned char lds[];
    Frame F;
    F.lds = (LAS unsigned char*)lds;
    const int wave0 = __builtin_amdgcn_readfirstlane(threadIdx.x >> 6);
    F.tid = threadIdx.x; F.lane = F.tid & 63; F.wave = wave0; F.G = gridDim.x; F.bid = blockIdx.x;
    F.x = args.in[0]; F.ln1 = args.in[1]; F.w_in = args.in[2]; F.conv_qkv = args.in[3]; F.a_log = args.in[4]; F.dt_bias = args.in[5]; F.gdn_norm = args.in[6];
    F.w_out = args.in[7]; F.ln2 = args.in[8]; F.w_gate = args.in[9]; F.w_up = args.in[10]; F.ffn_conv = args.in[11]; F.w_down = args.in[12]; F.ln_f = args.in[13];
    F.out = args.out; F.ws = args.ws;
    volatile LAS unsigned* MISC = (volatile LAS unsigned*)(F.lds + MISC_OFF);
    for (int u = F.tid; u < (LDS_BYTES - LDSCTL_OFF) / 4; u += NTHREADS) ((LAS unsigned*)(F.lds + LDSCTL_OFF))[u] = 0u;
    __syncthreads();
    unsigned* ctl = (unsigned*)(F.ws + WS_CTL);
#if !MK_SPLIT
    XcdBarrier bar = xcd_barrier_post(ctl + CW_BAR, MISC + 8);
#endif
    const int lo = args.ph_lo, hi = args.ph_hi;
    float* sumsq = (float*)(F.ws + WS_SUMSQ);
    int seam = 0;
#if MK_SPLIT
#define SEAM() do { } while (0)
#else
#ifndef SEAM_REP
#define SEAM_REP 0
#endif
#ifndef SEAM_CG
#define SEAM_CG 0
#endif
#define SEAM() do { if (SEAM_CG && seam == 0) { cg::this_grid().sync(); } else { xcd_barrier(bar); for (int sr_ = 0; sr_ < SEAM_REP; ++sr_) xcd_barrier(bar); } ++seam; } while (0)
#endif
#define REFRESH() do { int ln_ = (int)__builtin_amdgcn_mbcnt_hi(~0u, __builtin_amdgcn_mbcnt_lo(~0u, 0u)); asm volatile("" : "+v"(ln_)); int w_ = wave0; asm volatile("" : "+s"(w_)); F.lane = ln_; F.wave = w_; F.tid = w_ * 64 + ln_; } while (0)
#define IN(k) (lo <= (k) && (k) < hi)
#define BOTH(k) (IN(k) && IN((k) + 1))
#ifndef PH_MASK
#define PH_MASK 0xff
#endif
#ifndef ALIGN_PLAIN
#define ALIGN_PLAIN true
#endif
#ifndef REP_PHASE
#define REP_PHASE -1
#endif
#ifndef REP_N
#define REP_N 0
#endif
#define NREP(id) (1 + ((REP_PHASE) == (id) ? (REP_N) : 0))
    if ((PH_MASK & 1) && IN(0)) { for (int rep = 0; rep < NREP(0); ++rep) { REFRESH(); phase_p0(F); }

#if !MK_SPLIT
        __syncthreads(); xcd_census(bar);
#endif
        if (BOTH(0)) SEAM(); }
    for (int l = 0; l < DEPTH; ++l) {
        const int pb = 1 + 6 * l;
        const float* ss1 = sumsq + (size_t)(2 * l) * T;
        float* ss2 = sumsq + (size_t)(2 * l + 1) * T;
        float* ss3 = sumsq + (size_t)(2 * l + 2) * T;
        if ((PH_MASK & 2) && IN(pb + 0)) {
            REFRESH();
            pg8::Gemm g{(const bf16*)(F.ws + WS_XB), (const bf16*)(F.ws + WS_WIN) + (size_t)l * NIN * DM, T, NIN, DM}; pg8::StaticOrder S; S.init(T, NIN, F.G, F.bid);
            pg8::EpiProj E{(bf16*)(F.ws + WS_PA), 1536, (bf16*)(F.ws + WS_PREST), 2048, 6, ss1, F.gdn_norm + l * 128, (const PG8_LAS float*)(F.lds + pg8::SIDE_OFF),
                            F.conv_qkv + (size_t)l * 4 * 1536, (float*)(F.ws + WS_QFIRST), (float*)(F.ws + WS_QLAST), (PG8_LAS pg8::f32x4*)(F.lds + XL_OFF), 0};
#ifdef PROBE_NULL_REP
            for (int rep = 0; rep < NREP(1); ++rep) { E.skip = (rep + 1 < NREP(1)); pg8::gemm_phase<pg8::EpiProj, pg8::StaticOrder, ALIGN_PLAIN, PG8_SP2>(F.lds + RING_OFF, g, S, E, F.tid); }
#else
            for (int rep = 0; rep < NREP(1); ++rep) pg8::gemm_phase<pg8::EpiProj, pg8::StaticOrder, ALIGN_PLAIN, PG8_SP2>(F.lds + RING_OFF, g, S, E, F.tid);
#endif
#ifdef PROBE_NULL_GEMM
            for (int rep = 0; rep < PROBE_NULL_GEMM; ++rep) { pg8::EpiNull En; pg8::gemm_phase<pg8::EpiNull, pg8::StaticOrder, true, PG8_SP2>(F.lds + RING_OFF, g, S, En, F.tid); }
#endif
            REFRESH(); logits_phase(F, l, ss1);
            if (BOTH(pb + 0)) SEAM();
        }
        if ((PH_MASK & 8) && IN(pb + 1)) { for (int rep = 0; rep < NREP(3); ++rep) { REFRESH(); phase_mixer(F, l, ss1, l + 2 * rep); } if (BOTH(pb + 1)) SEAM(); }
        if ((PH_MASK & 16) && IN(pb + 2)) {
            REFRESH();
            pg8::Gemm g{(const bf16*)(F.ws + WS_Y), (const bf16*)(F.ws + WS_WOUT) + (size_t)l * DM * DM, T, DM, DM}; pg8::StaticOrder S; S.init(T, DM, F.G, F.bid);
            pg8::EpiResid E{l == 0 ? F.x : F.out, F.out, (bf16*)(F.ws + WS_XB), ss2};
            pg8::gemm_phase<pg8::EpiResid, pg8::StaticOrder, ALIGN_PLAIN, PG8_SP2>(F.lds + RING_OFF, g, S, E, F.tid);
            if (BOTH(pb + 2)) SEAM();
        }
        if ((PH_MASK & 32) && IN(pb + 3)) {
            REFRESH();
            pg8::Gemm g{(const bf16*)(F.ws + WS_XB), (const bf16*)(F.ws + WS_WGU) + (size_t)l * NGU * DM, T, NGU, DM}; pg8::StaticOrder S; S.init(T, NGU, F.G, F.bid);
            pg8::EpiGateUp E{(bf16*)(F.ws + WS_ACT), ss2, F.ffn_conv + (size_t)l * 3 * DFF, (float*)(F.ws + WS_HFIRST), (float*)(F.ws + WS_UFIRST), (float*)(F.ws + WS_HLAST), (PG8_LAS pg8::f32x4*)(F.lds + XL_OFF), (const PG8_LAS float*)(F.lds + pg8::SIDE_OFF)};
            for (int rep = 0; rep < NREP(5); ++rep) pg8::gemm_phase<pg8::EpiGateUp, pg8::StaticOrder, true, PG8_SP2>(F.lds + RING_OFF, g, S, E, F.tid);
            if (BOTH(pb + 3)) SEAM();
        }
#ifndef MERGE_FIXUP
#define MERGE_FIXUP 1
#endif
        if (!MERGE_FIXUP && (PH_MASK & 64) && IN(pb + 4)) { REFRESH(); phase_fixup(F, l); if (BOTH(pb + 4)) SEAM(); }
        if ((PH_MASK & 128) && IN(pb + 5)) {
            REFRESH();
            pg8::Gemm g{(const bf16*)(F.ws + WS_ACT), (const bf16*)(F.ws + WS_WD) + (size_t)l * DM * DFF, T, DM, DFF}; pg8::StaticOrder S; S.init(T, DM, F.G, F.bid);
            if (MERGE_FIXUP) { pg8::Unit fu; int lastpm = -1; for (int ui = 0; S.next(ui, fu); ++ui) if (fu.pm != lastpm) { fixup_panel(F, l, fu.pm); lastpm = fu.pm; } VM_WAIT(); __syncthreads(); }
            pg8::EpiResid E{F.out, F.out, (bf16*)(F.ws + WS_XB), ss3};
            pg8::gemm_phase<pg8::EpiResid, pg8::StaticOrder, ALIGN_PLAIN, PG8_SP2>(F.lds + RING_OFF, g, S, E, F.tid);
            if (BOTH(pb + 5)) SEAM();
        }
    }
    if (IN(NPHASE - 1)) { REFRESH(); } if (IN(NPHASE - 1)) phase_final(F, sumsq + (size_t)(2 * DEPTH) * T);
#undef IN
#undef BOTH
#undef SEAM
}

extern "C" void kernel_launch(void* const* d_in, const int* in_sizes, int n_in, void* d_out, int out_size, void* d_ws, size_t ws_size, hipStream_t stream) {
    static int grid = 0;
    if (grid == 0) {
        if (n_in != 14 || in_sizes[0] != T * DM || out_size != T * DM || ws_size < WS_END) { fprintf(stderr, "kernel_launch: unexpected shapes (n_in %d, in0 %d, out %d, ws %zu < %zu)\n", n_in, n_in > 0 ? in_sizes[0] : -1, out_size, ws_size, (size_t)WS_END); grid = -1; return; }
        int dev = 0, cus = 0, per_cu = 0;
        if (hipGetDevice(&dev) != hipSuccess || hipDeviceGetAttribute(&cus, hipDeviceAttributeMultiprocessorCount, dev) != hipSuccess) { grid = -1; return; }
        if (hipFuncSetAttribute((const void*)mk_fwd, hipFuncAttributeMaxDynamicSharedMemorySize, LDS_BYTES) != hipSuccess) { fprintf(stderr, "kernel_launch: hipFuncSetAttribute failed\n"); grid = -1; return; }
        if (hipOccupancyMaxActiveBlocksPerMultiprocessor(&per_cu, (const void*)mk_fwd, NTHREADS, LDS_BYTES) != hipSuccess || per_cu < 1) { fprintf(stderr, "kernel_launch: occupancy query says %d blocks per CU\n", per_cu); (void)hipGetLastError(); grid = -1; return; }
        grid = cus;
        if ((T * 12) % (grid * 4) != 0) { fprintf(stderr, "kernel_launch: grid %d does not divide the naive prep items\n", grid); grid = -1; return; }
    }
    if (grid < 0) return;
    if (hipMemsetAsync((char*)d_ws + WS_CTL, 0, CTL_ZERO_BYTES, stream) != hipSuccess) { fprintf(stderr, "kernel_launch: memset failed\n"); return; }
    Args a{};
    for (int i = 0; i < 14; ++i) a.in[i] = (const float*)d_in[i];
    a.out = (float*)d_out; a.ws = (unsigned char*)d_ws;
#if MK_SPLIT
    for (int ph = 0; ph < NPHASE; ++ph) { a.ph_lo = ph; a.ph_hi = ph + 1; hipLaunchKernelGGL(mk_fwd, dim3(grid), dim3(NTHREADS), LDS_BYTES, stream, a); }
#else
    a.ph_lo = 0; a.ph_hi = NPHASE;
    void* kargs[] = {&a};
    hipError_t e = hipLaunchCooperativeKernel((const void*)mk_fwd, dim3(grid), dim3(NTHREADS), kargs, LDS_BYTES, stream);
    if (e != hipSuccess) fprintf(stderr, "kernel_launch: cooperative launch failed: %s (grid %d)\n", hipGetErrorString(e), grid);
#endif
}
```

Measured before the change: 2.494 ms.

## Keep residual stream in bf16 with fixed-point sum-of-squares atomics

```diff
diff --git a/kernel.hip b/kernel.hip
--- a/kernel.hip
+++ b/kernel.hip
@@ -20,6 +20,9 @@
 __host__ __device__ __forceinline__ void stage_rc(int b, int& R, int& C) { const int st = b / 1024, sb = b % 1024, swz = sb ^ (((sb >> 9) & 1) << 5); R = (st >> 1) * 16 + swz / 64; C = (st & 1) * 32 + (swz % 64) / 2; }
 __host__ __device__ __forceinline__ int perm32(int rho) { const int n = rho >> 4, i = rho & 15; return 8 * (i >> 2) + 4 * n + (i & 3); }
 
+typedef unsigned long long ssq_t;
+__device__ __forceinline__ ssq_t ssq_pack(float s) { return (ssq_t)(s * 1048576.0f); }
+__device__ __forceinline__ float ssq_val(ssq_t q) { return (float)(unsigned)(q >> 20) + (float)((unsigned)q & 0xfffffu) * (1.0f / 1048576.0f); }
 struct Unit { int pm, pn; };
 struct Gemm { const bf16_t* A; const bf16_t* Bt; int M, N, K; };
 
@@ -42,7 +45,7 @@
 __device__ __forceinline__ unsigned cvt_pk_bf16(float lo, float hi) { const f32v2_t v = {lo, hi}; return __builtin_bit_cast(unsigned, __builtin_convertvector(v, bf16v2_t)); }
 typedef unsigned u32x2 __attribute__((ext_vector_type(2)));
 constexpr float RMS_EPS = 1e-6f;
-constexpr int SIDE_OFF = 143360, SIDE_BYTES = 8192;
+constexpr int SIDE_OFF = 143360, SIDE_BYTES = 8192, SIDE_SSQ = 6144  ;
 
 __device__ __forceinline__ float dpp_ror1(float v) { return __builtin_bit_cast(float, __builtin_amdgcn_update_dpp(0, __builtin_bit_cast(int, v), 0x121, 0xf, 0xf, false)); }
 __device__ __forceinline__ float dpp_ror2(float v) { return __builtin_bit_cast(float, __builtin_amdgcn_update_dpp(0, __builtin_bit_cast(int, v), 0x122, 0xf, 0xf, false)); }
@@ -57,17 +60,20 @@
 template <int K> __device__ __forceinline__ f32x4 prevv(f32x4 g, f32x4 gp) { return (f32x4){dpp_prev<K>(g[0], gp[0]), dpp_prev<K>(g[1], gp[1]), dpp_prev<K>(g[2], gp[2]), dpp_prev<K>(g[3], gp[3])}; }
 __device__ __forceinline__ float silu_f(float v) { return v * __builtin_amdgcn_rcpf(1.0f + __builtin_amdgcn_exp2f(-1.44269504089f * v)); }
 struct EpiProj {
-    static constexpr bool PERM = true, AFTER_DRAIN = false, IDEMPOTENT = false;
-    bf16_t* O0; int ld0; bf16_t* O1; int ld1; int split_pn; const float* sumsq; const float* zgain; const PG8_LAS float* sidef;
+    static constexpr bool PERM = true, AFTER_DRAIN = false, IDEMPOTENT = false, TWICE = true;
+#ifdef PROBE_EPI_TWICE
+    __device__ __forceinline__ bool twice(const Unit& u) const { return (PROBE_EPI_TWICE == 1) ? (u.pn < split_pn) : (PROBE_EPI_TWICE == 2) ? (u.pn >= split_pn) : false; }
+#endif
+    bf16_t* O0; int ld0; bf16_t* O1; int ld1; int split_pn; const ssq_t* sumsq; const float* zgain; const PG8_LAS float* sidef;
     const float* cw  ; float* qfirst; float* qlast  ; PG8_LAS f32x4* xl  ;
     int skip;
     __device__ __forceinline__ void side(const Unit& u, PG8_LAS unsigned char* lds, int par, int wid, int lane_in) const {
         int lane = lane_in; asm volatile("" : "+v"(lane));
-        if (wid == 0) __builtin_amdgcn_global_load_lds((const unsigned*)(sumsq + u.pm * BM + 4 * lane), (PG8_LAS unsigned*)(lds + SIDE_OFF + par * SIDE_BYTES), 16, 0, 0);
+        if (wid == 0 || wid == 7) __builtin_amdgcn_global_load_lds((const unsigned*)(sumsq + u.pm * BM + (wid ? 128 : 0) + 2 * lane), (PG8_LAS unsigned*)(lds + SIDE_OFF + par * SIDE_BYTES + SIDE_SSQ + (wid ? 1024 : 0)), 16, 0, 0);
         if (wid == 1) __builtin_amdgcn_global_load_lds((const unsigned*)(zgain + 4 * (lane & 31)), (PG8_LAS unsigned*)(lds + SIDE_OFF + par * SIDE_BYTES + 1024), 16, 0, 0);
         if (wid >= 2 && wid < 6 && u.pn < split_pn) __builtin_amdgcn_global_load_lds((const unsigned*)(cw + (wid - 2) * 1536 + u.pn * BM + 4 * lane), (PG8_LAS unsigned*)(lds + SIDE_OFF + par * SIDE_BYTES + 2048 + (wid - 2) * 1024), 16, 0, 0);
     }
-    __device__ __forceinline__ void operator()(f32x4 (&acc)[2][2][4][2], const Unit& u, int wr, int wc, int fr, int fq, int par) const {
+    __device__ __forceinline__ void operator()(f32x4 (&acc)[2][2][4][2], const Unit& u, int wr, int wc, int fr, int fq, int par, bool unit_scale = false) const {
         if (skip) {
 #pragma unroll
             for (int ai = 0; ai < 2; ++ai)
@@ -80,7 +86,7 @@
 #pragma unroll
         for (int ai = 0; ai < 2; ++ai)
 #pragma unroll
-            for (int m = 0; m < 4; ++m) { const float rs = __builtin_amdgcn_rsqf(sf[wr * 64 + fr + ai * HALF + m * 16] * (1.0f / 1024.0f) + RMS_EPS);
+            for (int m = 0; m < 4; ++m) { float rs = __builtin_amdgcn_rsqf(ssq_val(*(const PG8_LAS ssq_t*)((const PG8_LAS unsigned char*)sf + SIDE_SSQ + 8 * (wr * 64 + fr + ai * HALF + m * 16))) * (1.0f / 1024.0f) + RMS_EPS); if (unit_scale) rs = 1.0f;
 #pragma unroll
                 for (int bj = 0; bj < 2; ++bj)
 #pragma unroll
@@ -148,7 +154,7 @@
     }
 };
 struct EpiNull {
-    static constexpr bool PERM = true, AFTER_DRAIN = false, IDEMPOTENT = true;
+    static constexpr bool PERM = true, AFTER_DRAIN = false, IDEMPOTENT = true, TWICE = false;
     __device__ __forceinline__ void side(const Unit&, PG8_LAS unsigned char*, int, int, int) const {}
     __device__ __forceinline__ void operator()(f32x4 (&acc)[2][2][4][2], const Unit&, int, int, int, int, int) const {
 #pragma unroll
@@ -160,50 +166,52 @@
     }
 };
 struct EpiResid {
-    static constexpr bool PERM = false, AFTER_DRAIN = false, IDEMPOTENT = false;
-    const float* xi; float* xo; bf16_t* xb; float* sumsq;
+    static constexpr bool PERM = true, AFTER_DRAIN = false, IDEMPOTENT = false, TWICE = false;
+    bf16_t* xb; ssq_t* sumsq;
     __device__ __forceinline__ void side(const Unit&, PG8_LAS unsigned char*, int, int, int) const {}
     __device__ __forceinline__ void operator()(f32x4 (&acc)[2][2][4][2], const Unit& u, int wr, int wc, int fr, int fq, int par) const {
-        const int row0 = u.pm * BM + wr * 64 + fr, col0 = u.pn * BM + wc * 32 + 4 * fq;
+        const int row0 = u.pm * BM + wr * 64 + fr, col0 = u.pn * BM + wc * 32 + 8 * fq;
 #pragma unroll
         for (int ai = 0; ai < 2; ++ai) {
-            f32x4 r[4][2][2];
-#pragma unroll
-            for (int m = 0; m < 4; ++m) { const size_t off = (size_t)(row0 + ai * HALF + m * 16) * 1024 + col0;
-#pragma unroll
-                for (int bj = 0; bj < 2; ++bj)
-#pragma unroll
-                    for (int n = 0; n < 2; ++n) r[m][bj][n] = *(const f32x4*)(xi + off + bj * HALF + n * 16); }
+            u32x4 r[4][2];
+#pragma unroll
+            for (int m = 0; m < 4; ++m)
+#pragma unroll
+                for (int bj = 0; bj < 2; ++bj) r[m][bj] = *(const u32x4*)(xb + (size_t)(row0 + ai * HALF + m * 16) * 1024 + col0 + bj * HALF);
             asm volatile("" ::: "memory");
 #pragma unroll
-            for (int m = 0; m < 4; ++m) { const int row = row0 + ai * HALF + m * 16; const size_t off = (size_t)row * 1024 + col0; float ss = 0.f;
-#pragma unroll
-                for (int bj = 0; bj < 2; ++bj)
-#pragma unroll
-                    for (int n = 0; n < 2; ++n) { const f32x4 o = r[m][bj][n] + acc[ai][bj][m][n];
-                        *(f32x4*)(xo + off + bj * HALF + n * 16) = o; ss += (o[0] * o[0] + o[1] * o[1]) + (o[2] * o[2] + o[3] * o[3]);
-                        u32x2 w; w.x = cvt_pk_bf16(o[0], o[1]); w.y = cvt_pk_bf16(o[2], o[3]); *(u32x2*)(xb + off + bj * HALF + n * 16) = w; }
+            for (int m = 0; m < 4; ++m) { const int row = row0 + ai * HALF + m * 16; float ss = 0.f;
+#pragma unroll
+                for (int bj = 0; bj < 2; ++bj) { const u32x4 q = r[m][bj];
+                    const f32x4 o0 = (f32x4){__builtin_bit_cast(float, q.x << 16), __builtin_bit_cast(float, q.x & 0xffff0000u), __builtin_bit_cast(float, q.y << 16), __builtin_bit_cast(float, q.y & 0xffff0000u)} + acc[ai][bj][m][0];
+                    const f32x4 o1 = (f32x4){__builtin_bit_cast(float, q.z << 16), __builtin_bit_cast(float, q.z & 0xffff0000u), __builtin_bit_cast(float, q.w << 16), __builtin_bit_cast(float, q.w & 0xffff0000u)} + acc[ai][bj][m][1];
+                    ss += ((o0[0] * o0[0] + o0[1] * o0[1]) + (o0[2] * o0[2] + o0[3] * o0[3])) + ((o1[0] * o1[0] + o1[1] * o1[1]) + (o1[2] * o1[2] + o1[3] * o1[3]));
+                    u32x4 w; w.x = cvt_pk_bf16(o0[0], o0[1]); w.y = cvt_pk_bf16(o0[2], o0[3]); w.z = cvt_pk_bf16(o1[0], o1[1]); w.w = cvt_pk_bf16(o1[2], o1[3]);
+                    *(u32x4*)(xb + (size_t)row * 1024 + col0 + bj * HALF) = w; }
                 ss += __shfl_xor(ss, 16); ss += __shfl_xor(ss, 32);
-                if (fq == 0) atomicAdd(sumsq + row, ss); }
+                if (fq == 0) atomicAdd(sumsq + row, ssq_pack(ss)); }
         }
     }
 };
 struct EpiGateUp {
-    static constexpr bool PERM = true, AFTER_DRAIN = false, IDEMPOTENT = false;
-    bf16_t* act; const float* sumsq; const float* cw  ; float* hfirst; float* ufirst; float* hlast; PG8_LAS f32x4* xl  ; const PG8_LAS float* sidef;
+    static constexpr bool PERM = true, AFTER_DRAIN = false, IDEMPOTENT = false, TWICE = true;
+#ifdef PROBE_EPI_TWICE
+    __device__ __forceinline__ bool twice(const Unit& u) const { return PROBE_EPI_TWICE == 3; }
+#endif
+    bf16_t* act; const ssq_t* sumsq; const float* cw  ; float* hfirst; float* ufirst; float* hlast; PG8_LAS f32x4* xl  ; const PG8_LAS float* sidef;
     __device__ __forceinline__ void side(const Unit& u, PG8_LAS unsigned char* lds, int par, int wid, int lane_in) const {
         int lane = lane_in; asm volatile("" : "+v"(lane));
-        if (wid == 0) __builtin_amdgcn_global_load_lds((const unsigned*)(sumsq + u.pm * BM + 4 * lane), (PG8_LAS unsigned*)(lds + SIDE_OFF + par * SIDE_BYTES), 16, 0, 0);
+        if (wid == 0 || wid == 7) __builtin_amdgcn_global_load_lds((const unsigned*)(sumsq + u.pm * BM + (wid ? 128 : 0) + 2 * lane), (PG8_LAS unsigned*)(lds + SIDE_OFF + par * SIDE_BYTES + SIDE_SSQ + (wid ? 1024 : 0)), 16, 0, 0);
         if (wid == 1) __builtin_amdgcn_global_load_lds((const unsigned*)(cw + (lane >> 5) * 2816 + u.pn * 128 + 4 * (lane & 31)), (PG8_LAS unsigned*)(lds + SIDE_OFF + par * SIDE_BYTES + 1024), 16, 0, 0);
         if (wid == 2) __builtin_amdgcn_global_load_lds((const unsigned*)(cw + 2 * 2816 + u.pn * 128 + 4 * (lane & 31)), (PG8_LAS unsigned*)(lds + SIDE_OFF + par * SIDE_BYTES + 2048), 16, 0, 0);
     }
-    __device__ __forceinline__ void operator()(f32x4 (&acc)[2][2][4][2], const Unit& u, int wr, int wc, int fr, int fq, int par) const {
+    __device__ __forceinline__ void operator()(f32x4 (&acc)[2][2][4][2], const Unit& u, int wr, int wc, int fr, int fq, int par, bool unit_scale = false) const {
         const int row0 = u.pm * BM + wr * 64 + fr, colf = u.pn * 128 + wc * 32 + 8 * fq;
         const int wid = wr * 4 + wc; const PG8_LAS float* sf = sidef + par * (SIDE_BYTES / 4);
 #pragma unroll
         for (int ai = 0; ai < 2; ++ai)
 #pragma unroll
-            for (int m = 0; m < 4; ++m) { const float rs = __builtin_amdgcn_rsqf(sf[wr * 64 + fr + ai * HALF + m * 16] * (1.0f / 1024.0f) + RMS_EPS);
+            for (int m = 0; m < 4; ++m) { float rs = __builtin_amdgcn_rsqf(ssq_val(*(const PG8_LAS ssq_t*)((const PG8_LAS unsigned char*)sf + SIDE_SSQ + 8 * (wr * 64 + fr + ai * HALF + m * 16))) * (1.0f / 1024.0f) + RMS_EPS); if (unit_scale) rs = 1.0f;
 #pragma unroll
                 for (int bj = 0; bj < 2; ++bj)
 #pragma unroll
@@ -340,7 +348,7 @@
         if constexpr (ALIGN_EPI) { if (wr == 0) PG8_BAR; }
         if constexpr (!Epi::AFTER_DRAIN) { E(acc, cur, wr, wc, fr, fq, ui & 1);
 #ifdef PROBE_EPI_TWICE
-            if constexpr (Epi::IDEMPOTENT) E(acc, cur, wr, wc, fr, fq, ui & 1);
+            if constexpr (Epi::TWICE) { if (E.twice(cur)) E(acc, cur, wr, wc, fr, fq, ui & 1, true); }
 #endif
             S.done(cur); }
         if (!has_next) break;
@@ -384,18 +392,19 @@
 constexpr int NPHASE = 2 + 6 * DEPTH;
 constexpr size_t MiB = 1u << 20;
 constexpr size_t WS_CTL = 0, CTL_ZERO_BYTES = 2 * MiB;
-constexpr size_t WS_SUMSQ = 1 * MiB;
+constexpr size_t WS_SUMSQ = 512 * 1024;
+static_assert(WS_SUMSQ + 5 * (size_t)T * 8 <= CTL_ZERO_BYTES, "sumsq inside the zeroed region");
 constexpr size_t WS_WLOG = 2 * MiB;
 constexpr size_t WS_BG = 3 * MiB;
 constexpr size_t WS_HFIRST = 4 * MiB, WS_UFIRST = 7 * MiB, WS_HLAST = 10 * MiB;
 constexpr size_t WS_WIN = 16 * MiB, WS_WOUT = 30 * MiB, WS_WGU = 34 * MiB, WS_WD = 56 * MiB;
 constexpr size_t WS_XB = 68 * MiB;
-constexpr size_t WS_REC0 = 68 * MiB;
 constexpr size_t WS_PA = 132 * MiB;
 constexpr size_t WS_PREST = 228 * MiB;
 constexpr size_t WS_ACT = 132 * MiB;
 constexpr size_t WS_REC1 = 356 * MiB;
-constexpr size_t WS_Y = 437 * MiB;
+constexpr size_t WS_REC0 = 437 * MiB;
+#define Y_BASE(F) ((unsigned char*)(F).out)
 constexpr size_t WS_QFIRST = 501 * MiB, WS_QLAST = 504 * MiB;
 constexpr size_t WS_END = 507 * MiB;
 constexpr int REC_BYTES_C = 73728, REC0_N = 910;
@@ -549,7 +558,7 @@
     }
     for (int i = F.bid * NTHREADS + F.tid; i < DEPTH * 8 * DM; i += F.G * NTHREADS) { const int l = i / (8 * DM), j = (i / DM) % 8, k = i % DM;
         ((bf16*)(F.ws + WS_WLOG))[i] = (bf16)f2bf(F.w_in[(size_t)l * DM * INC + (size_t)k * INC + 2048 + j] * F.ln1[l * DM + k]); }
-    float* ss0 = (float*)(F.ws + WS_SUMSQ);
+    pg8::ssq_t* ss0 = (pg8::ssq_t*)(F.ws + WS_SUMSQ);
     for (int m0 = gw * 4; m0 < T; m0 += NGW * 4) {
         f32x4 v[4][4];
 #pragma unroll
@@ -564,13 +573,13 @@
             unsigned long long* o8 = (unsigned long long*)((bf16*)(F.ws + WS_XB) + (size_t)(m0 + r) * DM) + F.lane;
 #pragma unroll
             for (int j = 0; j < 4; ++j) o8[64 * j] = (unsigned long long)pk2(v[r][j].x, v[r][j].y) | ((unsigned long long)pk2(v[r][j].z, v[r][j].w) << 32);
-            if (F.lane == 0) ss0[m0 + r] = s; }
+            if (F.lane == 0) ss0[m0 + r] = pg8::ssq_pack(s); }
     }
 }
 constexpr int R_AQ = 32768, R_KT = 40960, R_U = 57344, REC_BYTES = REC_BYTES_C, REC_LDS = 57344, QTR = 14336;
 __device__ __forceinline__ constexpr int R_WNF(int f) { return 2048 * f; }
 __device__ __forceinline__ constexpr int R_QDF(int f) { return 2048 * f + 1024; }
-__device__ __forceinline__ unsigned char* rec_ptr(unsigned char* ws, int r) { return r < REC0_N ? ws + WS_REC0 + (size_t)r * REC_BYTES : ws + WS_REC1 + (size_t)(r - REC0_N) * REC_BYTES; }
+__device__ __forceinline__ unsigned char* rec_ptr(const Frame& F, int r) { return r < REC0_N ? F.ws + WS_REC0 + (size_t)r * REC_BYTES : F.ws + WS_REC1 + (size_t)(r - REC0_N) * REC_BYTES; }
 constexpr int R_DL = R_AQ + 2048;
 constexpr int PI_ST = 272, P_QB = 0, P_KB = 17408, P_RV = 34816, P_RK = 52224, P_AM = 69632, P_TT = 87040, P_TC = 104448, P_XT = 121856, P_YT = 124416, P_LG = 129024, P_GC = 131072, P_LP = 139264;
 __device__ __forceinline__ int kperm(int s, int hh, int jj) { return 16 * s + 8 * (jj >> 2) + 4 * hh + (jj & 3); }
@@ -605,7 +614,7 @@
     v += __builtin_bit_cast(float, __builtin_amdgcn_update_dpp(0, __builtin_bit_cast(int, v), 0x143, 0xc, 0xf, false));
     return __builtin_bit_cast(float, __builtin_amdgcn_readlane(__builtin_bit_cast(int, v), 63));
 }
-__device__ __forceinline__ void logits_phase(Frame& F, int l, const float* sumsq) {
+__device__ __forceinline__ void logits_phase(Frame& F, int l, const pg8::ssq_t* sumsq) {
     LAS unsigned char* L = F.lds; LAS float* LP = (LAS float*)(L + P_LP);
     const bf16* xb = (const bf16*)(F.ws + WS_XB); const bf16* wlb = (const bf16*)(F.ws + WS_WLOG) + (size_t)l * 8 * DM; float* bg = (float*)(F.ws + WS_BG);
     const int lane = F.lane, wave = F.wave, tid = F.tid, hh = lane >> 5, c31 = lane & 31; const float L2E = 1.44269504089f;
@@ -633,7 +642,7 @@
         { const int tok = tid >> 3, j = tid & 7; float s = 0.f;
 #pragma unroll
           for (int w = 0; w < 8; ++w) s += LP[(w * 64 + tok) * 8 + j];
-          s *= __builtin_amdgcn_rsqf(sumsq[t0 + tok] * (1.0f / 1024.0f) + 1e-6f);
+          s *= __builtin_amdgcn_rsqf(pg8::ssq_val(sumsq[t0 + tok]) * (1.0f / 1024.0f) + 1e-6f);
           if (j < 4) bg[(size_t)(t0 + tok) * 8 + j] = 1.0f / (1.0f + __expf(-s));
           else { const float xx = s + F.dt_bias[l * 4 + j - 4], e = __expf(fminf(xx, 20.f));
                const float sp = xx > 20.f ? xx : (e < 0.01f ? e * (1.0f - e * (0.5f - e * 0.33333333f)) : __logf(1.0f + e));
@@ -650,7 +659,7 @@
 #endif
 #define PREPREP(id) (1 + ((PREP_STAGE) == (id) ? (PREP_N) : 0))
 constexpr int CW_RF = 16384;
-__device__ __forceinline__ unsigned* gdn_prep_item(Frame& F, int l, const float* sumsq, int item, int fl, unsigned* pend) {
+__device__ __forceinline__ unsigned* gdn_prep_item(Frame& F, int l, const pg8::ssq_t* sumsq, int item, int fl, unsigned* pend) {
     LAS unsigned char* L = F.lds;
     LAS float* LG = (LAS float*)(L + P_LG); LAS float* GC = (LAS float*)(L + P_GC); LAS float* LP = (LAS float*)(L + P_LP);
     LAS float* AM = (LAS float*)(L + P_AM); LAS float* TT = (LAS float*)(L + P_TT); LAS float* TC = (LAS float*)(L + P_TC); LAS float* XT = (LAS float*)(L + P_XT); LAS float* YT = (LAS float*)(L + P_YT);
@@ -668,7 +677,7 @@
             for (int o = 1; o < 64; o <<= 1) { const float t = __shfl_up(g, o); if (lane >= o) g += t; }
             gcv = g; if (wave == 0) { LG[h * 64 + lane] = betav; GC[h * 64 + lane] = g; } }
         {
-            unsigned char* rec = rec_ptr(F.ws, (b * 4 + h) * 64 + n);
+            unsigned char* rec = rec_ptr(F, (b * 4 + h) * 64 + n);
             const long long dupd = (DUP_RECORDS && l == 0) ? (long long)((unsigned char*)F.out + (size_t)(((b * 4 + h) * 64 + n) % 1820) * REC_BYTES - rec) : 0ll;
             const LAS float* gc = GC + h * 64; const LAS float* beta = LG + h * 64;
             const float glast = __builtin_bit_cast(float, __builtin_amdgcn_readlane(__builtin_bit_cast(int, gcv), 63));
@@ -826,7 +835,7 @@
 
 constexpr int SC_OX = 8 * QTR, OXS = 136, OX_BYTES = 64 * OXS * 2;
 __device__ __forceinline__ void gdn_out_rows(Frame& F, const LAS unsigned char* ox, int pw, int l, int h, size_t tok0, const v4u (&z)[2][4]) {
-    const int lane = F.lane, q = lane & 3; bf16* y = (bf16*)(F.ws + WS_Y);
+    const int lane = F.lane, q = lane & 3; bf16* y = (bf16*)(Y_BASE(F));
 #pragma unroll
     for (int ps = 0; ps < 2; ++ps) { const int i = 32 * pw + 16 * ps + (lane >> 2);
         const LAS v4u* src = (const LAS v4u*)(ox + i * (OXS * 2) + q * 64); v4u o4[4]; float ss = 0.f;
@@ -880,7 +889,7 @@
     } else if (wave >= 4) {
         const int lw = wave - 4;
         auto issue = [&](int G) {
-            const unsigned char* src = rec_ptr(F.ws, rec0 + (G >> 2)) + (G & 3) * QTR + lw * 7168 + lane * 16; LAS unsigned char* dst = F.lds + (G & 7) * QTR + lw * 7168;
+            const unsigned char* src = rec_ptr(F, rec0 + (G >> 2)) + (G & 3) * QTR + lw * 7168 + lane * 16; LAS unsigned char* dst = F.lds + (G & 7) * QTR + lw * 7168;
 #pragma unroll
             for (int i = 0; i < 7; ++i) __builtin_amdgcn_global_load_lds((const unsigned*)(src + i * 1024), (LAS unsigned*)(dst + i * 1024), 16, 0, 0);
         };
@@ -906,7 +915,7 @@
             Sb[t][0] = (bf16x8){0, 0, 0, 0, 0, 0, 0, 0}; Sb[t][1] = Sb[t][0]; }
         v4u Uc[2][2], Un[2][2];
 #pragma unroll
-        for (int mi = 0; mi < 2; ++mi) { const v4u* up = (const v4u*)(rec_ptr(F.ws, rec0) + R_U + ((sl * 2 + mi) * 64 + lane) * 32); Uc[mi][0] = up[0]; Uc[mi][1] = up[1]; }
+        for (int mi = 0; mi < 2; ++mi) { const v4u* up = (const v4u*)(rec_ptr(F, rec0) + R_U + ((sl * 2 + mi) * 64 + lane) * 32); Uc[mi][0] = up[0]; Uc[mi][1] = up[1]; }
         __syncthreads();
         for (int n = 0; n < 64; ++n) {
 #define FRAG(fr) (*(const LAS bf16x8*)(F.lds + (((4 * n + (fr) / 14) & 7) * QTR) + ((fr) % 14) * 1024 + lane * 16))
@@ -921,7 +930,7 @@
                 for (int r = 0; r < 16; ++r) O[mi][r] = 0.f; }
             if (n + 1 < 64) {
 #pragma unroll
-                for (int mi = 0; mi < 2; ++mi) { const v4u* up = (const v4u*)(rec_ptr(F.ws, rec0 + n + 1) + R_U + ((sl * 2 + mi) * 64 + lane) * 32); Un[mi][0] = up[0]; Un[mi][1] = up[1]; } }
+                for (int mi = 0; mi < 2; ++mi) { const v4u* up = (const v4u*)(rec_ptr(F, rec0 + n + 1) + R_U + ((sl * 2 + mi) * 64 + lane) * 32); Un[mi][0] = up[0]; Un[mi][1] = up[1]; } }
 #pragma unroll
             for (int pf = 0; pf < 16; ++pf) { const int mi = pf >> 3, t = (pf >> 1) & 3, s = pf & 1;
                 const bf16x8 aw = FRAG(2 * pf), aq = FRAG(2 * pf + 1);
@@ -1092,7 +1101,7 @@
         if (cfg == 2) {
 #pragma unroll
             for (int i = 0; i < 4; ++i) { const int row = (lane >> 3) + 8 * i;
-                *(v4u*)((bf16*)(F.ws + WS_Y) + (tokb + (size_t)((i0 + row) * d + rr)) * 1024 + 512 + h * 64 + 8 * (lane & 7)) = *(const LAS v4u*)(vb0 + row * AT_VROW + 16 * (lane & 7)); } }
+                *(v4u*)((bf16*)(Y_BASE(F)) + (tokb + (size_t)((i0 + row) * d + rr)) * 1024 + 512 + h * 64 + 8 * (lane & 7)) = *(const LAS v4u*)(vb0 + row * AT_VROW + 16 * (lane & 7)); } }
     }
 }
 template <int CFG, bool NOBAR = false, int MODE = 0>
@@ -1112,7 +1121,7 @@
     if (CFG_LO <= 1 && 1 < CFG_HI) attn_cfg<1, NOBAR, MODE>(F, b, h, P0, slope_l2e);
     if (CFG_LO <= 2 && 2 < CFG_HI) attn_cfg<2, NOBAR, MODE>(F, b, h, P0, slope_l2e);
 }
-__device__ __forceinline__ void phase_mixer(Frame& F, int l, const float* sumsq, int qslot) {
+__device__ __forceinline__ void phase_mixer(Frame& F, int l, const pg8::ssq_t* sumsq, int qslot) {
     phase_gdn_scan(F, l, qslot);
     unsigned* ctr = (unsigned*)(F.ws + WS_CTL) + CW_ATTN + 64 * qslot;
     volatile LAS unsigned* bc = (volatile LAS unsigned*)(F.lds + LDSCTL_OFF + 64);
@@ -1179,22 +1188,24 @@
     }
 }
 static_assert(11 * NTHREADS == 2 * DFF, "fixup_panel covers 2 x DFF elements with 11 per thread");
-__device__ __forceinline__ void phase_final(Frame& F, const float* sumsq) {
+__device__ __forceinline__ void phase_final(Frame& F, const pg8::ssq_t* sumsq) {
     const int gw = F.bid * NWAVES + F.wave, NGW = F.G * NWAVES;
     const f32x4* g4 = (const f32x4*)F.ln_f + F.lane;
     f32x4 g[4];
 #pragma unroll
     for (int j = 0; j < 4; ++j) g[j] = g4[64 * j];
     for (int m0 = gw * 4; m0 < T; m0 += NGW * 4) {
-        f32x4 v[4][4]; float rs[4];
-#pragma unroll
-        for (int r = 0; r < 4; ++r) { const f32x4* xr = (const f32x4*)(F.out + (size_t)(m0 + r) * DM) + F.lane; rs[r] = __builtin_amdgcn_rsqf(sumsq[m0 + r] * (1.0f / 1024.0f) + 1e-6f);
+        uint2 v[4][4]; float rs[4];
+#pragma unroll
+        for (int r = 0; r < 4; ++r) { const uint2* xr = (const uint2*)((const bf16*)(F.ws + WS_XB) + (size_t)(m0 + r) * DM) + F.lane; rs[r] = __builtin_amdgcn_rsqf(pg8::ssq_val(sumsq[m0 + r]) * (1.0f / 1024.0f) + 1e-6f);
 #pragma unroll
             for (int j = 0; j < 4; ++j) v[r][j] = xr[64 * j]; }
 #pragma unroll
         for (int r = 0; r < 4; ++r) { f32x4* xr = (f32x4*)(F.out + (size_t)(m0 + r) * DM) + F.lane;
 #pragma unroll
-            for (int j = 0; j < 4; ++j) xr[64 * j] = v[r][j] * rs[r] * g[j]; }
+            for (int j = 0; j < 4; ++j) { const uint2 q = v[r][j];
+                const f32x4 x4 = {__builtin_bit_cast(float, q.x << 16), __builtin_bit_cast(float, q.x & 0xffff0000u), __builtin_bit_cast(float, q.y << 16), __builtin_bit_cast(float, q.y & 0xffff0000u)};
+                xr[64 * j] = x4 * rs[r] * g[j]; } }
     }
 }
 
@@ -1215,7 +1226,7 @@
     XcdBarrier bar = xcd_barrier_post(ctl + CW_BAR, MISC + 8);
 #endif
     const int lo = args.ph_lo, hi = args.ph_hi;
-    float* sumsq = (float*)(F.ws + WS_SUMSQ);
+    pg8::ssq_t* sumsq = (pg8::ssq_t*)(F.ws + WS_SUMSQ);
     int seam = 0;
 #if MK_SPLIT
 #define SEAM() do { } while (0)
@@ -1252,9 +1263,9 @@
         if (BOTH(0)) SEAM(); }
     for (int l = 0; l < DEPTH; ++l) {
         const int pb = 1 + 6 * l;
-        const float* ss1 = sumsq + (size_t)(2 * l) * T;
-        float* ss2 = sumsq + (size_t)(2 * l + 1) * T;
-        float* ss3 = sumsq + (size_t)(2 * l + 2) * T;
+        const pg8::ssq_t* ss1 = sumsq + (size_t)(2 * l) * T;
+        pg8::ssq_t* ss2 = sumsq + (size_t)(2 * l + 1) * T;
+        pg8::ssq_t* ss3 = sumsq + (size_t)(2 * l + 2) * T;
         if ((PH_MASK & 2) && IN(pb + 0)) {
             REFRESH();
             pg8::Gemm g{(const bf16*)(F.ws + WS_XB), (const bf16*)(F.ws + WS_WIN) + (size_t)l * NIN * DM, T, NIN, DM}; pg8::StaticOrder S; S.init(T, NIN, F.G, F.bid);
@@ -1274,8 +1285,8 @@
         if ((PH_MASK & 8) && IN(pb + 1)) { for (int rep = 0; rep < NREP(3); ++rep) { REFRESH(); phase_mixer(F, l, ss1, l + 2 * rep); } if (BOTH(pb + 1)) SEAM(); }
         if ((PH_MASK & 16) && IN(pb + 2)) {
             REFRESH();
-            pg8::Gemm g{(const bf16*)(F.ws + WS_Y), (const bf16*)(F.ws + WS_WOUT) + (size_t)l * DM * DM, T, DM, DM}; pg8::StaticOrder S; S.init(T, DM, F.G, F.bid);
-            pg8::EpiResid E{l == 0 ? F.x : F.out, F.out, (bf16*)(F.ws + WS_XB), ss2};
+            pg8::Gemm g{(const bf16*)(Y_BASE(F)), (const bf16*)(F.ws + WS_WOUT) + (size_t)l * DM * DM, T, DM, DM}; pg8::StaticOrder S; S.init(T, DM, F.G, F.bid);
+            pg8::EpiResid E{(bf16*)(F.ws + WS_XB), ss2};
             pg8::gemm_phase<pg8::EpiResid, pg8::StaticOrder, ALIGN_PLAIN, PG8_SP2>(F.lds + RING_OFF, g, S, E, F.tid);
             if (BOTH(pb + 2)) SEAM();
         }
@@ -1294,7 +1305,7 @@
             REFRESH();
             pg8::Gemm g{(const bf16*)(F.ws + WS_ACT), (const bf16*)(F.ws + WS_WD) + (size_t)l * DM * DFF, T, DM, DFF}; pg8::StaticOrder S; S.init(T, DM, F.G, F.bid);
             if (MERGE_FIXUP) { pg8::Unit fu; int lastpm = -1; for (int ui = 0; S.next(ui, fu); ++ui) if (fu.pm != lastpm) { fixup_panel(F, l, fu.pm); lastpm = fu.pm; } VM_WAIT(); __syncthreads(); }
-            pg8::EpiResid E{F.out, F.out, (bf16*)(F.ws + WS_XB), ss3};
+            pg8::EpiResid E{(bf16*)(F.ws + WS_XB), ss3};
             pg8::gemm_phase<pg8::EpiResid, pg8::StaticOrder, ALIGN_PLAIN, PG8_SP2>(F.lds + RING_OFF, g, S, E, F.tid);
             if (BOTH(pb + 5)) SEAM();
         }
```

Measured after the change: 2.291 ms. 1.09x faster.
